# Performance work log

Measured on AMD Instinct MI355X. Metric: run time of the kernel, lower is better.

Reference implementation:

```python
"""One inference step of a one-layer hybrid autoregressive decoder, run for a prompt group and a sample group that share the same weights.

Layer (post-norm, DeepNorm residual scaling alpha=(2*DEPTH)^(1/4)):
  x <- LN1(alpha*x + 0.5*SwiGLU_a(x))            macaron half-step FFN before mixing
  x <- LN2(alpha*x + W_out[MLA(x) ; RWKV7(x)])   parallel head groups, one combined input projection
  x <- LN3(alpha*x + 0.5*SwiGLU_b(x))            macaron half-step FFN after mixing

Inputs:
  x_prompt    (BATCH, SEQ, D_MODEL)              positions 0..SEQ-1
  x_sample    (DEC_BATCH, DEC_SEQ, D_MODEL)      positions PAST_LEN..PAST_LEN+DEC_SEQ-1
  cache_ckv   (DEPTH, N_PHYS, PAGE_SIZE, KV_RANK)   paged MLA compressed latent (after its RMSNorm)
  cache_krope (DEPTH, N_PHYS, PAGE_SIZE, ROPE_DIM)  paged decoupled rotary key (already rotated)
  state_wkv   (DEPTH, DEC_BATCH, RW_HEADS, RW_HEAD_DIM, RW_HEAD_DIM)  RWKV-7 matrix state [value, key]
  state_shift (DEPTH, DEC_BATCH, RW_COLS)        previous token's RWKV-group projection (token-shift buffer)
  page_table  (DEC_BATCH, N_PAGES) int32, N_PAGES = PAST_LEN // PAGE_SIZE, N_PHYS = 1.25 * DEC_BATCH * N_PAGES
  followed by the layer weights (leading DEPTH axis).

Output tuple:
  y_prompt     (BATCH, SEQ, D_MODEL)
  y_sample     (DEC_BATCH, DEC_SEQ, D_MODEL)
  ckv_prompt   (DEPTH, BATCH, SEQ, KV_RANK)       new latent rows
  krope_prompt (DEPTH, BATCH, SEQ, ROPE_DIM)      new rotary key rows
  wkv_prompt   (DEPTH, BATCH, RW_HEADS, RW_HEAD_DIM, RW_HEAD_DIM)
  shift_prompt (DEPTH, BATCH, RW_COLS)
  ckv_sample   (DEPTH, DEC_BATCH, DEC_SEQ, KV_RANK)
  krope_sample (DEPTH, DEC_BATCH, DEC_SEQ, ROPE_DIM)
  wkv_sample   (DEPTH, DEC_BATCH, RW_HEADS, RW_HEAD_DIM, RW_HEAD_DIM)
  shift_sample (DEPTH, DEC_BATCH, RW_COLS)
"""
import functools
import jax
import jax.numpy as jnp
from jax import lax

D_MODEL = 1024
BATCH = 4
SEQ = 8192
DEPTH = 1
DEC_BATCH = 128
DEC_SEQ = 8
PAST_LEN = 16384
PAGE_SIZE = 128

MLA_HEADS = 8
MLA_NOPE = 64
ROPE_DIM = 32
MLA_V = 64
Q_RANK = 256
KV_RANK = 128
RW_HEADS = 8
RW_HEAD_DIM = 64
RW_DIM = RW_HEADS * RW_HEAD_DIM
D_WLORA = 64
D_ALORA = 64
D_GLORA = 128
RW_COLS = 3 * RW_DIM + D_WLORA + D_ALORA + D_GLORA
D_MIX = MLA_HEADS * MLA_V + RW_DIM
IN_COLS = Q_RANK + KV_RANK + ROPE_DIM + RW_COLS
D_FF = 2816
ROPE_BASE = 10000.0
Q_BLOCK = 128
SM_SCALE = (MLA_NOPE + ROPE_DIM) ** -0.5
ALPHA = (2 * DEPTH) ** 0.25
BETA = (8 * DEPTH) ** -0.25
NEG = -1e30
LN_EPS = 1e-5
RMS_EPS = 1e-6
GN_EPS = 64e-5


def _layernorm(x, g, b):
    xf = x.astype(jnp.float32)
    mu = jnp.mean(xf, -1, keepdims=True)
    var = jnp.mean(jnp.square(xf - mu), -1, keepdims=True)
    return ((xf - mu) * lax.rsqrt(var + LN_EPS) * g + b).astype(x.dtype)


def _rmsnorm(x, g):
    xf = x.astype(jnp.float32)
    return (xf * lax.rsqrt(jnp.mean(jnp.square(xf), -1, keepdims=True) + RMS_EPS) * g).astype(x.dtype)


def _swiglu(x, w_gate, w_up, w_down):
    return (jax.nn.silu(x @ w_gate) * (x @ w_up)) @ w_down


def _rope_tables(pos):
    inv = ROPE_BASE ** (-jnp.arange(0, ROPE_DIM, 2, dtype=jnp.float32) / ROPE_DIM)
    ang = pos[:, None] * inv[None, :]
    return jnp.cos(ang), jnp.sin(ang)


def _rope(x, cos, sin):
    xf = x.astype(jnp.float32)
    x1, x2 = jnp.split(xf, 2, axis=-1)
    return jnp.concatenate([x1 * cos - x2 * sin, x1 * sin + x2 * cos], axis=-1).astype(x.dtype)


def _mla_scores(q_lat, q_rope, ckv, krope):
    return (jnp.einsum('bqhr,bkr->bhqk', q_lat, ckv)
            + jnp.einsum('bqhp,bkp->bhqk', q_rope, krope)) * SM_SCALE


def _prompt_attend(q_lat, q_rope, ckv, krope):
    B, S, H, R = q_lat.shape
    qb = min(Q_BLOCK, S)
    nb = S // qb
    ckv_f = ckv.astype(jnp.float32)
    kr_f = krope.astype(jnp.float32)
    ql = q_lat.astype(jnp.float32).reshape(B, nb, qb, H, R).transpose(1, 0, 2, 3, 4)
    qr = q_rope.astype(jnp.float32).reshape(B, nb, qb, H, ROPE_DIM).transpose(1, 0, 2, 3, 4)
    kpos = jnp.arange(S)

    def block(args):
        i, q_i, qr_i = args
        qpos = i * qb + jnp.arange(qb)
        s = _mla_scores(q_i, qr_i, ckv_f, kr_f)
        s = jnp.where((qpos[:, None] >= kpos[None, :])[None, None], s, NEG)
        p = jax.nn.softmax(s, axis=-1)
        return jnp.einsum('bhqk,bkr->bqhr', p, ckv_f)

    o = lax.map(block, (jnp.arange(nb), ql, qr))
    return o.transpose(1, 0, 2, 3, 4).reshape(B, S, H, R).astype(q_lat.dtype)


def _online_update(carry, s, vals):
    m, l, acc = carry
    m_new = jnp.maximum(m, jnp.max(s, axis=-1))
    corr = jnp.exp(m - m_new)
    p = jnp.exp(s - m_new[..., None])
    l = l * corr + jnp.sum(p, axis=-1)
    acc = acc * corr[..., None] + jnp.einsum('bhqk,bkr->bhqr', p, vals)
    return (m_new, l, acc)


def _sample_attend(q_lat, q_rope, ckv_new, kr_new, cache_ckv, cache_krope, page_table):
    B, Q, H, R = q_lat.shape
    qf = q_lat.astype(jnp.float32)
    qr = q_rope.astype(jnp.float32)
    init = (jnp.full((B, H, Q), NEG, jnp.float32), jnp.zeros((B, H, Q), jnp.float32),
            jnp.zeros((B, H, Q, R), jnp.float32))

    def body(carry, pages):
        ckv_b = cache_ckv[pages].astype(jnp.float32)
        kr_b = cache_krope[pages].astype(jnp.float32)
        return _online_update(carry, _mla_scores(qf, qr, ckv_b, kr_b), ckv_b), None

    carry, _ = lax.scan(body, init, page_table.T)
    cn = ckv_new.astype(jnp.float32)
    s = _mla_scores(qf, qr, cn, kr_new.astype(jnp.float32))
    s = jnp.where(jnp.tril(jnp.ones((Q, Q), bool))[None, None], s, NEG)
    m, l, acc = _online_update(carry, s, cn)
    return (acc / l[..., None]).transpose(0, 2, 1, 3).astype(q_lat.dtype)


def _rwkv7_recurrence(state0, r, decay, k, v, a, b):
    def step(S, inp):
        r_t, w_t, k_t, v_t, a_t, b_t = inp
        sa = jnp.einsum('bhvk,bhk->bhv', S, a_t)
        S = S * w_t[:, :, None, :] + sa[..., None] * b_t[:, :, None, :] + v_t[..., None] * k_t[:, :, None, :]
        return S, jnp.einsum('bhvk,bhk->bhv', S, r_t)

    xs = tuple(jnp.moveaxis(t, 1, 0) for t in (r, decay, k, v, a, b))
    S, ys = lax.scan(step, state0, xs)
    return S, jnp.moveaxis(ys, 0, 1)


def _token_mixer(x, pos, shift_buf, wkv0, attend, w_in, q_norm_g, w_uq, kv_norm_g, w_uk, w_uv,
                 shift_mu, w0, w_lora_up, a0, a_lora_up, g_lora_up, k_k, k_a, r_k, lnx_g, lnx_b, w_out):
    B, S, _ = x.shape
    proj = x @ w_in
    c_q, c_kv, k_rope, rw = jnp.split(proj, [Q_RANK, Q_RANK + KV_RANK, Q_RANK + KV_RANK + ROPE_DIM], axis=-1)
    q = jnp.einsum('bsc,chd->bshd', _rmsnorm(c_q, q_norm_g), w_uq)
    q_nope, q_rope = q[..., :MLA_NOPE], q[..., MLA_NOPE:]
    ckv = _rmsnorm(c_kv, kv_norm_g)
    cos, sin = _rope_tables(pos)
    q_rope = _rope(q_rope, cos[:, None], sin[:, None])
    k_rope = _rope(k_rope, cos, sin)
    q_lat = jnp.einsum('bshn,rhn->bshr', q_nope, w_uk)
    o_lat = attend(q_lat, q_rope, ckv, k_rope)
    y_mla = jnp.einsum('bshr,rhv->bshv', o_lat, w_uv).reshape(B, S, MLA_HEADS * MLA_V)
    prev = jnp.concatenate([shift_buf[:, None].astype(rw.dtype), rw[:, :-1]], axis=1)
    rws = (rw + (prev - rw) * shift_mu).astype(jnp.float32)
    r, k, v, dw, da, dg = jnp.split(rws, [RW_DIM, 2 * RW_DIM, 3 * RW_DIM, 3 * RW_DIM + D_WLORA,
                                          3 * RW_DIM + D_WLORA + D_ALORA], axis=-1)
    w = -jax.nn.softplus(-(w0 + jnp.tanh(dw) @ w_lora_up)) - 0.5
    decay = jnp.exp(-jnp.exp(w))
    a = jax.nn.sigmoid(a0 + da @ a_lora_up)
    g = jax.nn.sigmoid(dg) @ g_lora_up

    def heads(t):
        return t.reshape(B, S, RW_HEADS, RW_HEAD_DIM)

    kk = heads(k * k_k)
    kk = kk / jnp.maximum(jnp.sqrt(jnp.sum(jnp.square(kk), -1, keepdims=True)), 1e-12)
    k = k * (1.0 + (a - 1.0) * k_a)
    r_h, k_h, v_h, a_h = heads(r), heads(k), heads(v), heads(a)
    wkv, o = _rwkv7_recurrence(wkv0.astype(jnp.float32), r_h, heads(decay), k_h, v_h, -kk, kk * a_h)
    mu = jnp.mean(o, -1, keepdims=True)
    var = jnp.mean(jnp.square(o - mu), -1, keepdims=True)
    o = (o - mu) * lax.rsqrt(var + GN_EPS) * lnx_g.reshape(RW_HEADS, RW_HEAD_DIM) + lnx_b.reshape(RW_HEADS, RW_HEAD_DIM)
    o = o + jnp.sum(r_h * k_h * r_k, axis=-1, keepdims=True) * v_h
    y_rw = (o.reshape(B, S, RW_DIM) * g).astype(x.dtype)
    y = jnp.concatenate([y_mla, y_rw], axis=-1) @ w_out
    return y, ckv, k_rope, wkv, rw[:, -1]


def _layer(x, pos, shift_buf, wkv0, attend, lp, mp):
    x = _layernorm(ALPHA * x + 0.5 * _swiglu(x, lp['ffa_w_gate'], lp['ffa_w_up'], lp['ffa_w_down']),
                   lp['ln1_g'], lp['ln1_b'])
    m, ckv, kr, wkv, buf = _token_mixer(x, pos, shift_buf, wkv0, attend, **mp)
    x = _layernorm(ALPHA * x + m, lp['ln2_g'], lp['ln2_b'])
    x = _layernorm(ALPHA * x + 0.5 * _swiglu(x, lp['ffb_w_gate'], lp['ffb_w_up'], lp['ffb_w_down']),
                   lp['ln3_g'], lp['ln3_b'])
    return x, ckv, kr, wkv, buf


def setup_inputs(seed: int = 0) -> dict:
    key = jax.random.key(seed)
    ks = iter(jax.random.split(key, 48))
    f32 = jnp.float32

    def nrm(shape, scale):
        return jax.random.normal(next(ks), shape, f32) * scale

    def gain(shape):
        return 1.0 + nrm(shape, 0.05)

    def bias(shape):
        return nrm(shape, 0.02)

    L = DEPTH
    n_pages = PAST_LEN // PAGE_SIZE
    n_used = DEC_BATCH * n_pages
    n_phys = n_used + n_used // 4
    page_table = jax.random.permutation(next(ks), n_phys)[:n_used].reshape(DEC_BATCH, n_pages).astype(jnp.int32)
    return {
        'x_prompt': nrm((BATCH, SEQ, D_MODEL), 1.0),
        'x_sample': nrm((DEC_BATCH, DEC_SEQ, D_MODEL), 1.0),
        'cache_ckv': nrm((L, n_phys, PAGE_SIZE, KV_RANK), 1.0),
        'cache_krope': nrm((L, n_phys, PAGE_SIZE, ROPE_DIM), 1.0),
        'state_wkv': nrm((L, DEC_BATCH, RW_HEADS, RW_HEAD_DIM, RW_HEAD_DIM), 0.3),
        'state_shift': nrm((L, DEC_BATCH, RW_COLS), 1.0),
        'page_table': page_table,
        'ln1_g': gain((L, D_MODEL)),
        'ln1_b': bias((L, D_MODEL)),
        'ffa_w_gate': nrm((L, D_MODEL, D_FF), D_MODEL ** -0.5),
        'ffa_w_up': nrm((L, D_MODEL, D_FF), D_MODEL ** -0.5),
        'ffa_w_down': nrm((L, D_FF, D_MODEL), BETA * D_FF ** -0.5),
        'w_in': nrm((L, D_MODEL, IN_COLS), D_MODEL ** -0.5),
        'q_norm_g': gain((L, Q_RANK)),
        'w_uq': nrm((L, Q_RANK, MLA_HEADS, MLA_NOPE + ROPE_DIM), Q_RANK ** -0.5),
        'kv_norm_g': gain((L, KV_RANK)),
        'w_uk': nrm((L, KV_RANK, MLA_HEADS, MLA_NOPE), KV_RANK ** -0.5),
        'w_uv': nrm((L, KV_RANK, MLA_HEADS, MLA_V), KV_RANK ** -0.5),
        'shift_mu': jax.random.uniform(next(ks), (L, RW_COLS), f32),
        'w0': -1.0 + nrm((L, RW_DIM), 0.5),
        'w_lora_up': nrm((L, D_WLORA, RW_DIM), D_WLORA ** -0.5),
        'a0': nrm((L, RW_DIM), 0.1),
        'a_lora_up': nrm((L, D_ALORA, RW_DIM), D_ALORA ** -0.5),
        'g_lora_up': nrm((L, D_GLORA, RW_DIM), D_GLORA ** -0.5),
        'k_k': 0.85 + nrm((L, RW_DIM), 0.05),
        'k_a': 1.0 + nrm((L, RW_DIM), 0.05),
        'r_k': nrm((L, RW_HEADS, RW_HEAD_DIM), 0.1),
        'lnx_g': gain((L, RW_DIM)),
        'lnx_b': bias((L, RW_DIM)),
        'w_out': nrm((L, D_MIX, D_MODEL), BETA * D_MIX ** -0.5),
        'ln2_g': gain((L, D_MODEL)),
        'ln2_b': bias((L, D_MODEL)),
        'ffb_w_gate': nrm((L, D_MODEL, D_FF), D_MODEL ** -0.5),
        'ffb_w_up': nrm((L, D_MODEL, D_FF), D_MODEL ** -0.5),
        'ffb_w_down': nrm((L, D_FF, D_MODEL), BETA * D_FF ** -0.5),
        'ln3_g': gain((L, D_MODEL)),
        'ln3_b': bias((L, D_MODEL)),
    }


def reference(x_prompt, x_sample, cache_ckv, cache_krope, state_wkv, state_shift, page_table,
              ln1_g, ln1_b, ffa_w_gate, ffa_w_up, ffa_w_down, w_in, q_norm_g, w_uq, kv_norm_g, w_uk, w_uv,
              shift_mu, w0, w_lora_up, a0, a_lora_up, g_lora_up, k_k, k_a, r_k, lnx_g, lnx_b, w_out,
              ln2_g, ln2_b, ffb_w_gate, ffb_w_up, ffb_w_down, ln3_g, ln3_b):
    past_len = page_table.shape[1] * cache_ckv.shape[2]
    pos_p = jnp.arange(x_prompt.shape[1], dtype=jnp.float32)
    pos_s = jnp.arange(x_sample.shape[1], dtype=jnp.float32) + float(past_len)
    bp = x_prompt.shape[0]
    xp, xs = x_prompt, x_sample
    ckv_p, kr_p, wkv_p, sh_p = [], [], [], []
    ckv_s, kr_s, wkv_s, sh_s = [], [], [], []
    for l in range(DEPTH):
        lp = dict(ln1_g=ln1_g[l], ln1_b=ln1_b[l], ffa_w_gate=ffa_w_gate[l], ffa_w_up=ffa_w_up[l],
                  ffa_w_down=ffa_w_down[l], ln2_g=ln2_g[l], ln2_b=ln2_b[l], ffb_w_gate=ffb_w_gate[l],
                  ffb_w_up=ffb_w_up[l], ffb_w_down=ffb_w_down[l], ln3_g=ln3_g[l], ln3_b=ln3_b[l])
        mp = dict(w_in=w_in[l], q_norm_g=q_norm_g[l], w_uq=w_uq[l], kv_norm_g=kv_norm_g[l], w_uk=w_uk[l],
                  w_uv=w_uv[l], shift_mu=shift_mu[l], w0=w0[l], w_lora_up=w_lora_up[l], a0=a0[l],
                  a_lora_up=a_lora_up[l], g_lora_up=g_lora_up[l], k_k=k_k[l], k_a=k_a[l], r_k=r_k[l],
                  lnx_g=lnx_g[l], lnx_b=lnx_b[l], w_out=w_out[l])
        buf0 = jnp.zeros((bp, RW_COLS), xp.dtype)
        wkv0 = jnp.zeros((bp, RW_HEADS, RW_HEAD_DIM, RW_HEAD_DIM), jnp.float32)
        xp, c1, k1, s1, b1 = _layer(xp, pos_p, buf0, wkv0, _prompt_attend, lp, mp)
        attend_s = functools.partial(_sample_attend, cache_ckv=cache_ckv[l], cache_krope=cache_krope[l],
                                     page_table=page_table)
        xs, c2, k2, s2, b2 = _layer(xs, pos_s, state_shift[l], state_wkv[l], attend_s, lp, mp)
        ckv_p.append(c1); kr_p.append(k1); wkv_p.append(s1); sh_p.append(b1)
        ckv_s.append(c2); kr_s.append(k2); wkv_s.append(s2); sh_s.append(b2)
    return (xp, xs, jnp.stack(ckv_p), jnp.stack(kr_p), jnp.stack(wkv_p), jnp.stack(sh_p),
            jnp.stack(ckv_s), jnp.stack(kr_s), jnp.stack(wkv_s), jnp.stack(sh_s))
```

## Files before the change

### kernel.hip

```cpp
#include <hip/hip_runtime.h>
#include <cstdio>
#include <cstdint>
namespace pg8 {
#define PG8_LAS __attribute__((address_space(3)))
typedef unsigned short bf16_t;
typedef short bf16x8 __attribute__((ext_vector_type(8)));
typedef float f32x4 __attribute__((ext_vector_type(4)));
typedef unsigned u32x4 __attribute__((ext_vector_type(4)));
constexpr int BM = 256, BK = 64, HALF = 128, HTB = HALF * BK * 2  , STAGE_BYTES = 8 * HTB, NXCD = 8, WGM = 8;

__host__ __device__ __forceinline__ int lds_byte(int r, int c) { const int st = (r >> 4) * 2 + (c >> 5), rr = r & 15, cc = c & 31, ob = rr * 64 + cc * 2; return st * 1024 + (ob ^ (((ob >> 9) & 1) << 5)); }
__host__ __device__ __forceinline__ void stage_rc(int b, int& R, int& C) { const int st = b / 1024, sb = b % 1024, swz = sb ^ (((sb >> 9) & 1) << 5); R = (st >> 1) * 16 + swz / 64; C = (st & 1) * 32 + (swz % 64) / 2; }
__host__ __device__ __forceinline__ int perm32(int rho) { const int n = rho >> 4, i = rho & 15; return 8 * (i >> 2) + 4 * n + (i & 3); }

struct Unit { int pm, pn, pk; };
struct Gemm { const bf16_t* A; const bf16_t* Bt; int M, N, K, ld; };

struct StaticOrder {
    int nM, nN, nwg, G, c;
    __host__ __device__ void init(int M, int N, int G_, int c_) { nM = M / BM; nN = N / BM; nwg = nM * nN; G = G_; c = c_; }
    __host__ __device__ bool next(int i, Unit& u) const {
        const long L = (long)i * G + c; if (L >= nwg) return false;
        int wgid = (int)L; { const int q = nwg / NXCD, r = nwg % NXCD, xcd = wgid % NXCD, off = wgid / NXCD; wgid = (xcd < r ? xcd * (q + 1) : r * (q + 1) + (xcd - r) * q) + off; }
        const int nig = WGM * nN, gid = wgid / nig, fm = gid * WGM, gsz = (nM - fm) < WGM ? (nM - fm) : WGM;
        u.pm = fm + ((wgid % nig) % gsz); u.pn = (wgid % nig) / gsz; u.pk = 0; return true;
    }
    __device__ __forceinline__ void a_ready(const Unit&) const {}
    __device__ __forceinline__ void done(const Unit&) const {}
};
struct SplitOrder {
    int nM, nN, nK, pm0, G, c;
    __host__ __device__ void init(int nM_, int nN_, int nK_, int pm0_, int G_, int c_) { nM = nM_; nN = nN_; nK = nK_; pm0 = pm0_; G = G_; c = c_; }
    __host__ __device__ bool next(int i, Unit& u) const {
        const int L = i * G + c; if (L >= nM * nN * nK) return false;
        const int per = nM * nN, r = L % per; u.pk = L / per; u.pm = pm0 + r / nN; u.pn = r % nN; return true;
    }
    __device__ __forceinline__ void a_ready(const Unit&) const {}
    __device__ __forceinline__ void done(const Unit&) const {}
};
__device__ __forceinline__ unsigned cvt_pk_bf16(float lo, float hi) { unsigned r; asm volatile("v_cvt_pk_bf16_f32 %0, %1, %2" : "=v"(r) : "v"(lo), "v"(hi)); return r; }
__device__ __forceinline__ float silu_mul(float g, float u) { const float e = __builtin_amdgcn_exp2f(-1.4426950408889634f * g); return g * __builtin_amdgcn_rcpf(1.0f + e) * u; }

struct EpiSwiGLU {
    static constexpr bool PERM = true, AFTER_DRAIN = false;
    bf16_t* O; int ldo;
    __device__ __forceinline__ void operator()(const f32x4 (&acc)[2][2][4][2], const Unit& u, int wr, int wc, int fr, int fq) const {
        const int row0 = u.pm * BM + wr * 64 + fr, col0 = u.pn * HALF + wc * 32 + 8 * fq;
#pragma unroll
        for (int ai = 0; ai < 2; ++ai)
#pragma unroll
            for (int m = 0; m < 4; ++m) {
                bf16_t* rowp = O + (size_t)(row0 + ai * HALF + m * 16) * ldo + col0;
                const f32x4 g0 = acc[ai][0][m][0], g1 = acc[ai][0][m][1], u0 = acc[ai][1][m][0], u1 = acc[ai][1][m][1];
                u32x4 w;
                w.x = cvt_pk_bf16(silu_mul(g0[0], u0[0]), silu_mul(g0[1], u0[1])); w.y = cvt_pk_bf16(silu_mul(g0[2], u0[2]), silu_mul(g0[3], u0[3]));
                w.z = cvt_pk_bf16(silu_mul(g1[0], u1[0]), silu_mul(g1[1], u1[1])); w.w = cvt_pk_bf16(silu_mul(g1[2], u1[2]), silu_mul(g1[3], u1[3]));
                *(u32x4*)rowp = w;
            }
    }
};
struct EpiResid {
    static constexpr bool PERM = false, AFTER_DRAIN = false;
    const float* base0; const float* base1; int split; float* Z; int ldc; float alpha, sc;
    __device__ __forceinline__ void operator()(const f32x4 (&acc)[2][2][4][2], const Unit& u, int wr, int wc, int fr, int fq) const {
        const int row0 = u.pm * BM + wr * 64 + fr, col0 = u.pn * BM + wc * 32 + 4 * fq;
        const float* bp = (u.pm * BM < split) ? base0 : base1 - (size_t)split * ldc;
#pragma unroll
        for (int ai = 0; ai < 2; ++ai)
#pragma unroll
            for (int m = 0; m < 4; ++m) {
                const size_t off = (size_t)(row0 + ai * HALF + m * 16) * ldc + col0;
#pragma unroll
                for (int bj = 0; bj < 2; ++bj)
#pragma unroll
                    for (int n = 0; n < 2; ++n) { const size_t o = off + bj * HALF + n * 16; const f32x4 b = *(const f32x4*)(bp + o); *(f32x4*)(Z + o) = b * alpha + acc[ai][bj][m][n] * sc; }
            }
    }
};
struct EpiF32 {
    static constexpr bool PERM = false, AFTER_DRAIN = false;
    float* O; int ldc;
    __device__ __forceinline__ void operator()(const f32x4 (&acc)[2][2][4][2], const Unit& u, int wr, int wc, int fr, int fq) const {
        const int row0 = u.pm * BM + wr * 64 + fr, col0 = u.pn * BM + wc * 32 + 4 * fq;
#pragma unroll
        for (int ai = 0; ai < 2; ++ai)
#pragma unroll
            for (int m = 0; m < 4; ++m) {
                const size_t off = (size_t)(row0 + ai * HALF + m * 16) * ldc + col0;
#pragma unroll
                for (int bj = 0; bj < 2; ++bj)
#pragma unroll
                    for (int n = 0; n < 2; ++n) *(f32x4*)(O + off + bj * HALF + n * 16) = acc[ai][bj][m][n];
            }
    }
};
struct EpiPart {
    static constexpr bool PERM = false, AFTER_DRAIN = false;
    float* O; int ldc; int row0; size_t pstride;
    __device__ __forceinline__ void operator()(const f32x4 (&acc)[2][2][4][2], const Unit& u, int wr, int wc, int fr, int fq) const {
        const int rowb = u.pm * BM - row0 + wr * 64 + fr, col0 = u.pn * BM + wc * 32 + 4 * fq; float* Ob = O + (size_t)u.pk * pstride;
#pragma unroll
        for (int ai = 0; ai < 2; ++ai)
#pragma unroll
            for (int m = 0; m < 4; ++m) {
                const size_t off = (size_t)(rowb + ai * HALF + m * 16) * ldc + col0;
#pragma unroll
                for (int bj = 0; bj < 2; ++bj)
#pragma unroll
                    for (int n = 0; n < 2; ++n) *(f32x4*)(Ob + off + bj * HALF + n * 16) = acc[ai][bj][m][n];
            }
    }
};
struct EpiQ {
    static constexpr bool PERM = true, AFTER_DRAIN = false;
    bf16_t* Q; const float* cosT; const float* sinT; float qscale;
    __device__ __forceinline__ void operator()(const f32x4 (&acc)[2][2][4][2], const Unit& u, int wr, int wc, int fr, int fq) const {
        const int row0 = u.pm * BM + wr * 64 + fr;
        if (u.pn < 4) {
#pragma unroll
            for (int ai = 0; ai < 2; ++ai)
#pragma unroll
                for (int m = 0; m < 4; ++m) {
                    const int row = row0 + ai * HALF + m * 16;
#pragma unroll
                    for (int bj = 0; bj < 2; ++bj) {
                        bf16_t* p = Q + (size_t)row * 1280 + (2 * u.pn + bj) * 160 + wc * 32 + 8 * fq;
                        const f32x4 v0 = acc[ai][bj][m][0] * qscale, v1 = acc[ai][bj][m][1] * qscale;
                        u32x4 w; w.x = cvt_pk_bf16(v0[0], v0[1]); w.y = cvt_pk_bf16(v0[2], v0[3]); w.z = cvt_pk_bf16(v1[0], v1[1]); w.w = cvt_pk_bf16(v1[2], v1[3]);
                        *(u32x4*)p = w;
                    }
                }
        } else {
#pragma unroll
            for (int ai = 0; ai < 2; ++ai)
#pragma unroll
                for (int m = 0; m < 4; ++m) {
                    const int row = row0 + ai * HALF + m * 16;
                    const int tix = row < 32768 ? (row & 8191) : 8192 + ((row - 32768) & 7);
                    const f32x4 c = *(const f32x4*)(cosT + tix * 16 + 4 * fq), s = *(const f32x4*)(sinT + tix * 16 + 4 * fq);
#pragma unroll
                    for (int bj = 0; bj < 2; ++bj) {
                        bf16_t* p = Q + (size_t)row * 1280 + (4 * bj + wc) * 160 + 128 + 8 * fq;
                        const f32x4 v0 = acc[ai][bj][m][0], v1 = acc[ai][bj][m][1];
                        u32x4 w;
                        w.x = cvt_pk_bf16((v0[0] * c[0] - v0[1] * s[0]) * qscale, (v0[0] * s[0] + v0[1] * c[0]) * qscale);
                        w.y = cvt_pk_bf16((v0[2] * c[1] - v0[3] * s[1]) * qscale, (v0[2] * s[1] + v0[3] * c[1]) * qscale);
                        w.z = cvt_pk_bf16((v1[0] * c[2] - v1[1] * s[2]) * qscale, (v1[0] * s[2] + v1[1] * c[2]) * qscale);
                        w.w = cvt_pk_bf16((v1[2] * c[3] - v1[3] * s[3]) * qscale, (v1[2] * s[3] + v1[3] * c[3]) * qscale);
                        *(u32x4*)p = w;
                    }
                }
        }
    }
};
template <class Epi, class Sched, bool ALIGN_EPI = false, bool SP2 = false>
__device__ __forceinline__ void gemm_phase(PG8_LAS unsigned char* lds, const Gemm g, const Sched& S, const Epi& E) {
    const int tid = threadIdx.x, wid = __builtin_amdgcn_readfirstlane(tid >> 6), lane = tid & 63, wr = wid >> 2, wc = wid & 3, fr = lane & 15, fq = lane >> 4;
    const int K = g.K, LD = g.ld ? g.ld : g.K, nt = K / BK;
    unsigned voffA[2], voffB[2];
#pragma unroll
    for (int i = 0; i < 2; ++i) { int R, C; stage_rc(tid * 16 + i * 8192, R, C); const int Rb = Epi::PERM ? ((R & ~31) + perm32(R & 31)) : R;
        voffA[i] = (unsigned)(R * LD + C) * 2u; voffB[i] = (unsigned)(Rb * LD + C) * 2u; }
    const size_t kstep = (size_t)(BK * 2);
    const size_t hstep = (size_t)HALF * LD * 2;
    const size_t tstep = 2 * hstep;
    const unsigned ldsw = (unsigned)wid * 1024u;
    const int aoff = lds_byte(wr * 64 + fr, fq * 8), boff = lds_byte(wc * 32 + fr, fq * 8);
#define PG8_SA(b, h) (((b) * 2 + (h)) * HTB)
#define PG8_SB(b, h) ((4 + (b) * 2 + (h)) * HTB)
#define PG8_STAGE(bufoff, gbase, voff) do { _Pragma("unroll") for (int _i = 0; _i < 2; ++_i) \
        __builtin_amdgcn_global_load_lds((const unsigned*)((const char*)(gbase) + (voff)[_i]), (PG8_LAS unsigned*)(lds + (bufoff) + ldsw + _i * 8192), 16, 0, 0); } while (0)
#define PG8_LDA(dst, b, h) do { _Pragma("unroll") for (int m = 0; m < 4; ++m) _Pragma("unroll") for (int k = 0; k < 2; ++k) dst[m][k] = *(const PG8_LAS bf16x8*)(lds + PG8_SA(b, h) + aoff + m * 2048 + k * 1024); } while (0)
#define PG8_LDB(dst, b, h) do { _Pragma("unroll") for (int n = 0; n < 2; ++n) _Pragma("unroll") for (int k = 0; k < 2; ++k) dst[n][k] = *(const PG8_LAS bf16x8*)(lds + PG8_SB(b, h) + boff + n * 2048 + k * 1024); } while (0)
#define PG8_MMA(ai, bj, At, Bt) do { __builtin_amdgcn_s_setprio(1); _Pragma("unroll") for (int m = 0; m < 4; ++m) _Pragma("unroll") for (int n = 0; n < 2; ++n) _Pragma("unroll") for (int k = 0; k < 2; ++k) \
        acc[ai][bj][m][n] = __builtin_amdgcn_mfma_f32_16x16x32_bf16(Bt[n][k], At[m][k], acc[ai][bj][m][n], 0, 0, 0); __builtin_amdgcn_s_setprio(0); } while (0)
#define PG8_WAIT_V(n) asm volatile("s_waitcnt vmcnt(" #n ")" ::: "memory")
#define PG8_WAIT_L(n) asm volatile("s_waitcnt lgkmcnt(" #n ")" ::: "memory")
#define PG8_BAR __builtin_amdgcn_s_barrier()
#define PG8_SCHED __builtin_amdgcn_sched_barrier(0)
    Unit cur, nxt; int ui = 0;
    if (!S.next(0, cur)) return;
    f32x4 acc[2][2][4][2];
#pragma unroll
    for (int a = 0; a < 2; ++a)
#pragma unroll
        for (int b = 0; b < 2; ++b)
#pragma unroll
            for (int m = 0; m < 4; ++m)
#pragma unroll
                for (int n = 0; n < 2; ++n) acc[a][b][m][n] = (f32x4){0.f, 0.f, 0.f, 0.f};
    bf16x8 At[4][2], B0[2][2], B1[2][2];
    const size_t sstep = (size_t)K * 2;
    const char* cA = (const char*)g.A + (size_t)cur.pm * tstep + (size_t)cur.pk * sstep; const char* cB = (const char*)g.Bt + (size_t)cur.pn * tstep + (size_t)cur.pk * sstep;
    S.a_ready(cur);
    if constexpr (SP2) {
        PG8_STAGE(PG8_SB(0, 0), cB, voffB); PG8_STAGE(PG8_SB(0, 1), cB + hstep, voffB); PG8_STAGE(PG8_SA(0, 0), cA, voffA); PG8_STAGE(PG8_SA(0, 1), cA + hstep, voffA);
        if (wr == 1) PG8_BAR;
        PG8_WAIT_V(2); PG8_BAR;
        PG8_STAGE(PG8_SB(1, 0), cB + kstep, voffB); PG8_STAGE(PG8_SA(1, 0), cA + kstep, voffA); PG8_STAGE(PG8_SB(1, 1), cB + hstep + kstep, voffB);
        PG8_WAIT_V(6); PG8_BAR;
    } else {
        PG8_STAGE(PG8_SB(0, 0), cB, voffB); PG8_STAGE(PG8_SA(0, 0), cA, voffA); PG8_STAGE(PG8_SB(0, 1), cB + hstep, voffB); PG8_STAGE(PG8_SA(0, 1), cA + hstep, voffA);
        if (wr == 1) PG8_BAR;
        PG8_WAIT_V(4); PG8_BAR;
        PG8_STAGE(PG8_SB(1, 0), cB + kstep, voffB); PG8_STAGE(PG8_SA(1, 0), cA + kstep, voffA); PG8_STAGE(PG8_SB(1, 1), cB + hstep + kstep, voffB);
        PG8_WAIT_V(6); PG8_BAR;
    }
    for (;;) {
        const bool has_next = S.next(ui + 1, nxt);
        const char* nA = has_next ? (const char*)g.A + (size_t)nxt.pm * tstep + (size_t)nxt.pk * sstep : cA; const char* nB = has_next ? (const char*)g.Bt + (size_t)nxt.pn * tstep + (size_t)nxt.pk * sstep : cB;
        for (int t = 0; t < nt; t += 2) {
            const bool last = (t == nt - 2);
            const char* a1 = cA + (size_t)(t + 1) * kstep;
            const char* a2 = last ? nA : cA + (size_t)(t + 2) * kstep; const char* b2 = last ? nB : cB + (size_t)(t + 2) * kstep;
            const char* a3 = a2 + kstep; const char* b3 = b2 + kstep;
            if (last && has_next) S.a_ready(nxt);
            if constexpr (SP2) {
            PG8_LDB(B0, 0, 0); PG8_LDB(B1, 0, 1); PG8_SCHED; PG8_LDA(At, 0, 0); PG8_STAGE(PG8_SA(1, 1), a1 + hstep, voffA);
            PG8_WAIT_V(8); PG8_WAIT_L(0); PG8_BAR; PG8_MMA(0, 0, At, B0); PG8_MMA(0, 1, At, B1); PG8_BAR; PG8_SCHED;
            PG8_LDA(At, 0, 1); PG8_STAGE(PG8_SB(0, 0), b2, voffB); PG8_STAGE(PG8_SB(0, 1), b2 + hstep, voffB); PG8_STAGE(PG8_SA(0, 0), a2, voffA);
            PG8_WAIT_V(8); PG8_WAIT_L(0); PG8_BAR; PG8_MMA(1, 0, At, B0); PG8_MMA(1, 1, At, B1); PG8_BAR; PG8_SCHED;
            PG8_LDB(B0, 1, 0); PG8_LDB(B1, 1, 1); PG8_SCHED; PG8_LDA(At, 1, 0); PG8_STAGE(PG8_SA(0, 1), a2 + hstep, voffA);
            PG8_WAIT_V(8); PG8_WAIT_L(0); PG8_BAR; PG8_MMA(0, 0, At, B0); PG8_MMA(0, 1, At, B1); PG8_BAR; PG8_SCHED;
            PG8_LDA(At, 1, 1); PG8_STAGE(PG8_SB(1, 0), b3, voffB); PG8_STAGE(PG8_SB(1, 1), b3 + hstep, voffB); PG8_STAGE(PG8_SA(1, 0), a3, voffA);
            PG8_WAIT_V(8); PG8_WAIT_L(0); PG8_BAR; PG8_MMA(1, 0, At, B0); PG8_MMA(1, 1, At, B1); PG8_BAR; PG8_SCHED;
            } else {
            PG8_LDB(B0, 0, 0); PG8_SCHED; PG8_LDA(At, 0, 0); PG8_STAGE(PG8_SA(1, 1), a1 + hstep, voffA);
            PG8_WAIT_L(8); PG8_BAR; PG8_WAIT_L(0); PG8_MMA(0, 0, At, B0); PG8_BAR; PG8_SCHED;
            PG8_LDB(B1, 0, 1); PG8_STAGE(PG8_SB(0, 0), b2, voffB);
            PG8_BAR; PG8_WAIT_L(0); PG8_MMA(0, 1, At, B1); PG8_BAR;
            PG8_LDA(At, 0, 1); PG8_STAGE(PG8_SA(0, 0), a2, voffA);
            PG8_BAR; PG8_WAIT_L(0); PG8_MMA(1, 0, At, B0); PG8_BAR; PG8_SCHED;
            PG8_STAGE(PG8_SB(0, 1), b2 + hstep, voffB);
            PG8_WAIT_V(6); PG8_BAR; PG8_MMA(1, 1, At, B1); PG8_BAR;
            PG8_LDB(B0, 1, 0); PG8_SCHED; PG8_LDA(At, 1, 0); PG8_STAGE(PG8_SA(0, 1), a2 + hstep, voffA);
            PG8_WAIT_L(8); PG8_BAR; PG8_WAIT_L(0); PG8_MMA(0, 0, At, B0); PG8_BAR; PG8_SCHED;
            PG8_LDB(B1, 1, 1); PG8_STAGE(PG8_SB(1, 0), b3, voffB);
            PG8_BAR; PG8_WAIT_L(0); PG8_MMA(0, 1, At, B1); PG8_BAR;
            PG8_LDA(At, 1, 1); PG8_STAGE(PG8_SA(1, 0), a3, voffA);
            PG8_BAR; PG8_WAIT_L(0); PG8_MMA(1, 0, At, B0); PG8_BAR; PG8_SCHED;
            PG8_STAGE(PG8_SB(1, 1), b3 + hstep, voffB);
            PG8_WAIT_V(6); PG8_BAR; PG8_MMA(1, 1, At, B1); PG8_BAR;
            }
        }
        if constexpr (ALIGN_EPI) { if (wr == 0) PG8_BAR; }
        if constexpr (!Epi::AFTER_DRAIN) { E(acc, cur, wr, wc, fr, fq); S.done(cur); }
        if (!has_next) break;
#pragma unroll
        for (int a = 0; a < 2; ++a)
#pragma unroll
            for (int b = 0; b < 2; ++b)
#pragma unroll
                for (int m = 0; m < 4; ++m)
#pragma unroll
                    for (int n = 0; n < 2; ++n) acc[a][b][m][n] = (f32x4){0.f, 0.f, 0.f, 0.f};
        cur = nxt; cA = nA; cB = nB; ++ui;
        if constexpr (ALIGN_EPI) { if (wr == 1) PG8_BAR; }
    }
    PG8_WAIT_V(0);
    if constexpr (!ALIGN_EPI) { if (wr == 0) PG8_BAR; }
    PG8_BAR;
    if constexpr (Epi::AFTER_DRAIN) { E.fused(acc, cur, wr, wc, fr, fq, lds, wid, lane); S.done(cur); }
#undef PG8_SA
#undef PG8_SB
#undef PG8_STAGE
#undef PG8_LDA
#undef PG8_LDB
#undef PG8_MMA
#undef PG8_WAIT_V
#undef PG8_WAIT_L
#undef PG8_BAR
#undef PG8_SCHED
}
}
constexpr int NWAVES = 8;
constexpr int DM = 1024, SEQ = 8192, NB = 4, DB = 128, DS = 8, FF = 2816;
constexpr int MP = NB * SEQ, MS = DB * DS, M = MP + MS;
constexpr int QR = 256, KVR = 128, RD = 32, RWC = 1792, INC = 2208, INP = 2304, RWD = 512;
constexpr int NPAGE = 128, PAGE = 128;
constexpr float ALPHA = 1.189207115002721f;
constexpr float QSCALE = 0.10206207261596577f * 1.4426950408889634f;
constexpr float LN_EPS = 1e-5f, RMS_EPS = 1e-6f, GN_EPS = 64e-5f;
constexpr size_t O_YP = 0, O_YS = 33554432, O_CKVP = 34603008, O_KRP = 38797312, O_WKVP = 39845888, O_SHP = 39976960,
                 O_CKVS = 39984128, O_KRS = 40115200, O_WKVS = 40147968, O_SHS = 44342272, O_END = 44571648;
constexpr size_t MiB = 1u << 20;
constexpr size_t WS_CTL = 0, CTL_ZERO_BYTES = 1 * MiB;
constexpr size_t WS_WGUA = 2 * MiB, WS_WDA = 13 * MiB, WS_WGUB = 19 * MiB, WS_WDB = 30 * MiB, WS_WIN = 36 * MiB, WS_WQ = 41 * MiB, WS_WO = 42 * MiB, WS_WL = 45 * MiB, WS_ROPE = 46 * MiB;
constexpr size_t WS_XNB = 48 * MiB, WS_HB = 114 * MiB, WS_Z = 296 * MiB, WS_X1 = 428 * MiB, WS_X2 = 560 * MiB, WS_PROJ = 692 * MiB, WS_CQN = 989 * MiB, WS_QB = 1006 * MiB;
constexpr size_t WS_CKVB = 1089 * MiB, WS_KRB = 1098 * MiB, WS_RKV = 1101 * MiB, WS_LA = 1299 * MiB, WS_LO = 1316 * MiB, WS_SC5 = 1514 * MiB, WS_G = 1844 * MiB, WS_SCAL = 1910 * MiB;
constexpr size_t WS_Y = 1915 * MiB, WS_OM = 1981 * MiB, WS_PO = 2080 * MiB, WS_PML = 2112 * MiB, WS_PART = 2113 * MiB, WS_OPS = 2161 * MiB, WS_G15 = 2321 * MiB, WS_END = 2325 * MiB;
constexpr int ROPE_N = 8200;
constexpr int CW_TMO = 0, CW_QHEAD = 64, CW_BAR = 4096;
constexpr int RING_OFF = 0, RING_BYTES = 131072, LDSCTL_OFF = RING_BYTES, MISC_OFF = LDSCTL_OFF + 320, LDS_BYTES = 147456;

#define GAS __attribute__((address_space(1)))
#define LAS __attribute__((address_space(3)))
typedef unsigned short bf16;
typedef unsigned v4u __attribute__((ext_vector_type(4)));
typedef unsigned v2u __attribute__((ext_vector_type(2)));
typedef float f32x4 __attribute__((ext_vector_type(4)));
typedef float f32x2 __attribute__((ext_vector_type(2)));
typedef short bf16x8 __attribute__((ext_vector_type(8)));
typedef short s16x4 __attribute__((ext_vector_type(4)));
typedef float f32x16 __attribute__((ext_vector_type(16)));
typedef GAS unsigned gu32;
#define RLX_AGENT __ATOMIC_RELAXED, __HIP_MEMORY_SCOPE_AGENT
#define DI __device__ __forceinline__
DI unsigned f2bf(float f) { unsigned u = __builtin_bit_cast(unsigned, f); return (u + 0x7fffu + ((u >> 16) & 1u)) >> 16; }
DI unsigned pk2(float lo, float hi) { return f2bf(lo) | (f2bf(hi) << 16); }
DI float wave_sum(float v) {
#pragma unroll
    for (int o = 1; o < 64; o <<= 1) v += __shfl_xor(v, o);
    return v;
}
#define XB_TMO      128
#define XB_XCNT(j)  (256  + 64 * (j))
#define XB_XSUB(j)  (1280 + 64 * (j))
#define XB_XGEN(j)  (2304 + 64 * (j))
#define XB_TOP      3328
#define XB_TOPGEN   3392
#define XCD_BAR_WORDS 3456
#define XB_SPIN_CAP (1u << 18)

__device__ __forceinline__ unsigned xb_ld(unsigned* p)              { return __hip_atomic_load(p, __ATOMIC_RELAXED, __HIP_MEMORY_SCOPE_AGENT); }
__device__ __forceinline__ unsigned xb_add(unsigned* p, unsigned v) { return __hip_atomic_fetch_add(p, v, __ATOMIC_RELAXED, __HIP_MEMORY_SCOPE_AGENT); }
__device__ __forceinline__ unsigned xb_xcc_id() { return (unsigned)__builtin_amdgcn_s_getreg((3 << 11) | 20) & 0xFu; }
#define XB_SPIN(cond, bar) do { unsigned _sp = 0; while (cond) { __builtin_amdgcn_s_sleep(1); \
    if ((++_sp & 255u) == 0u) { if (xb_ld(&(bar)[XB_TMO])) break; if (_sp > XB_SPIN_CAP) { atomicAdd(&(bar)[XB_TMO], 1u); break; } } } } while (0)

struct XcdBarrier {
    unsigned* bar; unsigned x;
    volatile LAS unsigned* st;
};

__device__ __forceinline__ XcdBarrier xcd_barrier_post(unsigned* bar, volatile LAS unsigned* st) {
    XcdBarrier b; b.bar = bar; b.x = xb_xcc_id(); b.st = st;
    if (threadIdx.x == 0) (void)xb_add(&bar[XB_XCNT(b.x)], 1u);
    return b;
}
__device__ __forceinline__ void xcd_barrier_complete(unsigned* bar, unsigned x, unsigned& nloc, unsigned& nx) {
    const unsigned G = gridDim.x * gridDim.y * gridDim.z;
    unsigned sum, cnt, mine, sp = 0u;
    for (;;) {
        sum = 0u; cnt = 0u; mine = 0u;
#pragma unroll
        for (unsigned j = 0; j < 16; ++j) { const unsigned c = xb_ld(&bar[XB_XCNT(j)]); sum += c; cnt += (c > 0u) ? 1u : 0u; mine = (j == x) ? c : mine; }
        if (sum == G) break;
        __builtin_amdgcn_s_sleep(1);
        if ((++sp & 255u) == 0u) { if (xb_ld(&bar[XB_TMO])) break; if (sp > XB_SPIN_CAP) { atomicAdd(&bar[XB_TMO], 1u); break; } }
    }
    nloc = mine > 0u ? mine : 1u; nx = cnt > 0u ? cnt : 1u;
}

__device__ __forceinline__ void xcd_barrier(const XcdBarrier& b) {
    asm volatile("s_waitcnt vmcnt(0)" ::: "memory");
    __syncthreads();
    if (threadIdx.x == 0) {
        unsigned* bar = b.bar;
        __builtin_amdgcn_s_waitcnt(0);
        unsigned nloc = b.st[0], nx = b.st[1];
        if (nloc == 0u) { xcd_barrier_complete(bar, b.x, nloc, nx); b.st[0] = nloc; b.st[1] = nx; }
        const unsigned old = xb_add(&bar[XB_XSUB(b.x)], 1u);
        const unsigned gen = old / nloc;
        if (old + 1u == (gen + 1u) * nloc) {
            __builtin_amdgcn_fence(__ATOMIC_RELEASE, "agent");
            asm volatile("s_waitcnt vmcnt(0)" ::: "memory");
            const unsigned og = xb_add(&bar[XB_TOP], 1u);
            const unsigned tg = og / nx;
            if (og + 1u == (tg + 1u) * nx) xb_add(&bar[XB_TOPGEN], 1u);
            else XB_SPIN(xb_ld(&bar[XB_TOPGEN]) == tg, bar);
            __builtin_amdgcn_fence(__ATOMIC_ACQUIRE, "agent");
            xb_add(&bar[XB_XGEN(b.x)], 1u);
            asm volatile("s_waitcnt vmcnt(0)" ::: "memory");
        } else {
            XB_SPIN(xb_ld(&bar[XB_XGEN(b.x)]) == gen, bar);
            __builtin_amdgcn_fence(__ATOMIC_ACQUIRE, "agent");
            asm volatile("s_waitcnt vmcnt(0)" ::: "memory");
        }
    }
    __syncthreads();
}
DI void p0_transpose_item(const float* W, int K, int N, bf16* WT, int kb, int nb, int drow0, LAS float* scr, int lane) {
    const int k0 = 64 * kb, n0 = 32 * nb;
#pragma unroll 8
    for (int i = 0; i < 32; ++i) { const int kk = 2 * i + (lane >> 5); scr[kk * 33 + (lane & 31)] = W[(size_t)(k0 + kk) * N + n0 + (lane & 31)]; }
    asm volatile("s_waitcnt lgkmcnt(0)" ::: "memory");
    const int c = lane & 7;
#pragma unroll
    for (int j = 0; j < 4; ++j) { const int n = (lane >> 3) + 8 * j; const LAS float* s = scr + (8 * c) * 33 + n;
        v4u o; o.x = pk2(s[0 * 33], s[1 * 33]); o.y = pk2(s[2 * 33], s[3 * 33]); o.z = pk2(s[4 * 33], s[5 * 33]); o.w = pk2(s[6 * 33], s[7 * 33]);
        *(GAS v4u*)(WT + (size_t)(drow0 + n) * K + k0 + 8 * c) = o; }
    asm volatile("s_waitcnt lgkmcnt(0)" ::: "memory");
}
DI int gu_row(int n, int up) { return 256 * (n >> 7) + (n & 127) + (up ? 128 : 0); }

DI void sincos_d(double r, double& s, double& c) {
    const double z = r * r;
    double ps = -9.18368986379554601e-29; ps = ps * z + 6.44695028438447359e-26; ps = ps * z - 3.86817017063068413e-23; ps = ps * z + 1.95729410633912626e-20; ps = ps * z - 8.22063524662432950e-18;
    ps = ps * z + 2.81145725434552060e-15; ps = ps * z - 7.64716373181981641e-13; ps = ps * z + 1.60590438368216133e-10; ps = ps * z - 2.50521083854417202e-08; ps = ps * z + 2.75573192239858925e-06;
    ps = ps * z - 1.98412698412698413e-04; ps = ps * z + 8.33333333333333322e-03; ps = ps * z - 1.66666666666666657e-01; ps = ps * z + 1.0; s = ps * r;
    double pc = 3.27988923706983776e-30; pc = pc * z - 2.47959626322479759e-27; pc = pc * z + 1.61173757109611839e-24; pc = pc * z - 8.89679139245057408e-22; pc = pc * z + 4.11031762331216484e-19;
    pc = pc * z - 1.56192069685862253e-16; pc = pc * z + 4.77947733238738525e-14; pc = pc * z - 1.14707455977297245e-11; pc = pc * z + 2.08767569878681002e-09; pc = pc * z - 2.75573192239858883e-07;
    pc = pc * z + 2.48015873015873016e-05; pc = pc * z - 1.38888888888888894e-03; pc = pc * z + 4.16666666666666644e-02; pc = pc * z - 0.5; pc = pc * z + 1.0; c = pc;
}

struct Args { const float* in[37]; float* out; unsigned char* ws; int ph_lo, ph_hi; };
static_assert(sizeof(Args) == 37 * 8 + 8 + 8 + 8, "Args has no padding");
typedef const __attribute__((address_space(4))) Args Ptrs;
DI Ptrs* args_here() { Ptrs* p = (Ptrs*)__builtin_amdgcn_kernarg_segment_ptr(); asm volatile("" : "+s"(p)); return p; }

DI void p0_prologue(const Ptrs& P, LAS unsigned char* lds, int gw, int NGW, int wave, int lane) {
    unsigned char* ws = P.ws;
    LAS float* scr = (LAS float*)(lds + RING_OFF + wave * 16384);
    constexpr int I_GU = (DM / 64) * (FF / 32), I_D = (FF / 64) * (DM / 32), I_IN = (DM / 64) * (INC / 32);
    constexpr int NITEMS = 6 * I_GU + I_IN;
    for (int it = gw; it < NITEMS; it += NGW) {
        int r = it;
        if (r < 4 * I_GU) {
            const int which = r / I_GU; r -= which * I_GU; const int nblk = FF / 32, kb = r / nblk, nb = r % nblk;
            const float* W = which == 0 ? P.in[9] : which == 1 ? P.in[10] : which == 2 ? P.in[32] : P.in[33];
            bf16* WT = (bf16*)(ws + (which < 2 ? WS_WGUA : WS_WGUB));
            p0_transpose_item(W, DM, FF, WT, kb, nb, gu_row(32 * nb, which & 1), scr, lane); continue; }
        r -= 4 * I_GU;
        if (r < 2 * I_D) { const int which = r / I_D; r -= which * I_D; const int nblk = DM / 32, kb = r / nblk, nb = r % nblk;
            p0_transpose_item(which ? P.in[34] : P.in[11], FF, DM, (bf16*)(ws + (which ? WS_WDB : WS_WDA)), kb, nb, 32 * nb, scr, lane); continue; }
        r -= 2 * I_D;
        { const int nblk = INC / 32, kb = r / nblk, nb = r % nblk; p0_transpose_item(P.in[12], DM, INC, (bf16*)(ws + WS_WIN), kb, nb, 32 * nb, scr, lane); }
    }
    const int gt = gw * 64 + lane, NGT = NGW * 64;
    { GAS v4u* z = (GAS v4u*)(ws + WS_WIN + (size_t)INC * DM * 2); for (int i = gt; i < (INP - INC) * DM * 2 / 16; i += NGT) z[i] = (v4u){0u, 0u, 0u, 0u}; }
    { bf16* WL = (bf16*)(ws + WS_WL); const float* wl = P.in[20]; const float* al = P.in[22]; const float* gl = P.in[23];
      for (int i = gt; i < 1536 * 256; i += NGT) { const int n = i >> 8, k = i & 255; float v = 0.f;
          if (n < 512) { if (k < 64) v = wl[k * 512 + n]; }
          else if (n < 1024) { if (k >= 64 && k < 128) v = al[(k - 64) * 512 + (n - 512)]; }
          else { if (k >= 128) v = gl[(k - 128) * 512 + (n - 1024)]; }
          WL[i] = (bf16)f2bf(v); } }
    { bf16* WQ = (bf16*)(ws + WS_WQ); const float* uq = P.in[14]; const float* uk = P.in[16];
      for (int i = gt; i < 1280 * 256; i += NGT) { const int n = i >> 8, c = i & 255; float v;
          if (n < 1024) { const int hd = n >> 7, r = n & 127; const float* a = uq + c * 768 + hd * 96; const float* b = uk + r * 512 + hd * 64; float s = 0.f;
              for (int j = 0; j < 64; ++j) s += a[j] * b[j]; v = s; }
          else { const int hd = (n - 1024) >> 5, cp = (n - 1024) & 31, p = (cp >> 1) + 16 * (cp & 1); v = uq[c * 768 + hd * 96 + 64 + p]; }
          WQ[i] = (bf16)f2bf(v); } }
    { bf16* WO = (bf16*)(ws + WS_WO); const float* uv = P.in[17]; const float* wo = P.in[29];
      for (int i = gt; i < 1536 * 1024; i += NGT) { const int k = i >> 10, n = i & 1023; float v;
          if (k < 1024) { const int hd = k >> 7, r = k & 127; const float* a = uv + r * 512 + hd * 64; const float* b = wo + (size_t)(hd * 64) * 1024 + n; float s = 0.f;
              for (int j = 0; j < 64; ++j) s += a[j] * b[(size_t)j * 1024]; v = s; }
          else v = wo[(size_t)(512 + k - 1024) * 1024 + n];
          WO[(size_t)n * 1536 + k] = (bf16)f2bf(v); } }
    { float* ct = (float*)(ws + WS_ROPE); float* st = ct + ROPE_N * 16;
      for (int i = gt; i < ROPE_N * 16; i += NGT) { const int tix = i >> 4, f = i & 15; const double pos = (double)(tix < 8192 ? tix : 16384 + (tix - 8192));
          double inv = 1.0; for (int q = 0; q < f; ++q) inv *= 0.5623413251903491;
          const double ang = pos * inv; const double kq = __builtin_rint(ang * 0.15915494309189535); const double r = __builtin_fma(-kq, 6.283185307179586, ang) - kq * 2.4492935982947064e-16;
          double s, c; sincos_d(r, s, c); ct[i] = (float)c; st[i] = (float)s; } }
    { bf16* XNB = (bf16*)(ws + WS_XNB);
      for (int m = gw; m < M; m += NGW) { const float* xr = m < MP ? P.in[0] + (size_t)m * DM : P.in[1] + (size_t)(m - MP) * DM;
          const GAS f32x4* x4 = (const GAS f32x4*)xr + lane; GAS v2u* o = (GAS v2u*)(XNB + (size_t)m * DM) + lane;
#pragma unroll
          for (int j = 0; j < 4; ++j) { const f32x4 v = x4[64 * j]; o[64 * j] = (v2u){pk2(v.x, v.y), pk2(v.z, v.w)}; } } }
}

DI void ln_phase(const float* Z, const float* g, const float* b, float* Xf, bf16* Xb, const float* part, int nk, const float* sbase, float alpha, float sc, int gw, int NGW, int lane) {
    f32x4 gv[4], bv[4];
#pragma unroll
    for (int j = 0; j < 4; ++j) { gv[j] = ((const GAS f32x4*)g)[lane + 64 * j]; bv[j] = ((const GAS f32x4*)b)[lane + 64 * j]; }
    for (int m = gw; m < M; m += NGW) {
        f32x4 v[4]; float s = 0.f;
        if (m < MP) {
            const GAS f32x4* zr = (const GAS f32x4*)(Z + (size_t)m * DM) + lane;
#pragma unroll
            for (int j = 0; j < 4; ++j) v[j] = zr[64 * j];
        } else {
            const GAS f32x4* br = (const GAS f32x4*)(sbase + (size_t)(m - MP) * DM) + lane; f32x4 a[4];
#pragma unroll
            for (int j = 0; j < 4; ++j) { v[j] = br[64 * j] * alpha; a[j] = (f32x4){0.f, 0.f, 0.f, 0.f}; }
            for (int k = 0; k < nk; ++k) { const GAS f32x4* pr = (const GAS f32x4*)(part + ((size_t)k * MS + (m - MP)) * DM) + lane;
#pragma unroll
                for (int j = 0; j < 4; ++j) a[j] += pr[64 * j]; }
#pragma unroll
            for (int j = 0; j < 4; ++j) v[j] += a[j] * sc;
        }
#pragma unroll
        for (int j = 0; j < 4; ++j) s += (v[j].x + v[j].y) + (v[j].z + v[j].w);
        const float mean = wave_sum(s) * (1.f / DM); float s2 = 0.f;
#pragma unroll
        for (int j = 0; j < 4; ++j) { v[j] = v[j] - mean; s2 += (v[j].x * v[j].x + v[j].y * v[j].y) + (v[j].z * v[j].z + v[j].w * v[j].w); }
        const float rstd = 1.f / sqrtf(wave_sum(s2) * (1.f / DM) + LN_EPS);
#pragma unroll
        for (int j = 0; j < 4; ++j) { v[j] = v[j] * rstd * gv[j] + bv[j]; }
        if (Xf) { GAS f32x4* o = (GAS f32x4*)(Xf + (size_t)m * DM) + lane;
#pragma unroll
            for (int j = 0; j < 4; ++j) o[64 * j] = v[j]; }
        if (Xb) { GAS v2u* o = (GAS v2u*)(Xb + (size_t)m * DM) + lane;
#pragma unroll
            for (int j = 0; j < 4; ++j) o[64 * j] = (v2u){pk2(v[j].x, v[j].y), pk2(v[j].z, v[j].w)}; }
    }
}

DI void prep_a(const Ptrs& P, int gw, int NGW, int lane) {
    unsigned char* ws = P.ws;
    const float* PROJ = (const float*)(ws + WS_PROJ);
    bf16* CQN = (bf16*)(ws + WS_CQN); bf16* CKVB = (bf16*)(ws + WS_CKVB); bf16* KRB = (bf16*)(ws + WS_KRB);
    float* RKV = (float*)(ws + WS_RKV); bf16* LA = (bf16*)(ws + WS_LA);
    const float* ct = (const float*)(ws + WS_ROPE); const float* st = ct + ROPE_N * 16;
    const float* qg = P.in[13]; const float* kg = P.in[15]; const float* mu = P.in[18]; const float* sshift = P.in[5];
    const f32x4 qg4 = ((const GAS f32x4*)qg)[lane]; const f32x2 kg2 = ((const GAS f32x2*)kg)[lane];
    f32x4 mu4[7];
#pragma unroll
    for (int i = 0; i < 7; ++i) mu4[i] = ((const GAS f32x4*)mu)[lane + 64 * i];
    for (int m = gw; m < M; m += NGW) {
        const bool samp = m >= MP; const int ms = m - MP;
        const int bb = samp ? (ms >> 3) : (m >> 13), t = samp ? (ms & 7) : (m & 8191), tix = samp ? 8192 + t : t;
        const float* pr = PROJ + (size_t)m * INP;
        { const f32x4 v = ((const GAS f32x4*)pr)[lane]; const float ss = wave_sum((v.x * v.x + v.y * v.y) + (v.z * v.z + v.w * v.w));
          const float rs = 1.f / sqrtf(ss * (1.f / QR) + RMS_EPS);
          ((GAS v2u*)(CQN + (size_t)m * QR))[lane] = (v2u){pk2(v.x * rs * qg4.x, v.y * rs * qg4.y), pk2(v.z * rs * qg4.z, v.w * rs * qg4.w)}; }
        { const f32x2 v = ((const GAS f32x2*)(pr + QR))[lane]; const float ss = wave_sum(v.x * v.x + v.y * v.y);
          const float rs = 1.f / sqrtf(ss * (1.f / KVR) + RMS_EPS); const float a = v.x * rs * kg2.x, b = v.y * rs * kg2.y;
          float* o = samp ? P.out + O_CKVS + (size_t)ms * KVR : P.out + O_CKVP + (size_t)m * KVR;
          ((GAS f32x2*)o)[lane] = (f32x2){a, b}; ((GAS unsigned*)(CKVB + (size_t)m * KVR))[lane] = pk2(a, b); }
        { const int l31 = lane & 31; const float v = pr[QR + KVR + l31]; const float pv = __shfl_xor(v, 16); const int p = lane & 15;
          const float c = ct[tix * 16 + p], s = st[tix * 16 + p];
          const float o = (l31 < 16) ? v * c - pv * s : pv * s + v * c;
          if (lane < 32) { float* op = samp ? P.out + O_KRS + (size_t)ms * RD : P.out + O_KRP + (size_t)m * RD; op[lane] = o; }
          const float ohi = __shfl_down(o, 16);
          if (lane < 16) ((GAS unsigned*)(KRB + (size_t)m * RD))[lane] = pk2(o, ohi); }
        { const GAS f32x4* rw4 = (const GAS f32x4*)(pr + (INC - RWC));
          const GAS f32x4* pv4 = (t == 0) ? (samp ? (const GAS f32x4*)(sshift + (size_t)bb * RWC) : (const GAS f32x4*)nullptr) : (const GAS f32x4*)(pr - INP + (INC - RWC));
          const bool last = samp ? (t == DS - 1) : (t == SEQ - 1);
          float* sh = samp ? P.out + O_SHS + (size_t)bb * RWC : P.out + O_SHP + (size_t)bb * RWC;
#pragma unroll
          for (int i = 0; i < 7; ++i) {
              const f32x4 r = rw4[lane + 64 * i]; const f32x4 pv = pv4 ? pv4[lane + 64 * i] : (f32x4){0.f, 0.f, 0.f, 0.f};
              const f32x4 x = r + (pv - r) * mu4[i];
              if (last) ((GAS f32x4*)sh)[lane + 64 * i] = r;
              if (i < 6) ((GAS f32x4*)(RKV + (size_t)m * 1536))[lane + 64 * i] = x;
              else { f32x4 y;
                  if (lane < 16) { for (int j = 0; j < 4; ++j) { const float e = __expf(2.f * x[j]); y[j] = 1.f - 2.f / (e + 1.f); } }
                  else if (lane < 32) y = x;
                  else { for (int j = 0; j < 4; ++j) y[j] = 1.f / (1.f + __expf(-x[j])); }
                  ((GAS v2u*)(LA + (size_t)m * 256))[lane] = (v2u){pk2(y.x, y.y), pk2(y.z, y.w)}; }
          } }
    }
}

DI float red8(float v) { v += __shfl_xor(v, 1); v += __shfl_xor(v, 2); v += __shfl_xor(v, 4); return v; }
DI void prep_c(const Ptrs& P, int gw, int NGW, int lane) {
    unsigned char* ws = P.ws;
    const float* RKV = (const float*)(ws + WS_RKV); const float* LO = (const float*)(ws + WS_LO);
    float* SC5 = (float*)(ws + WS_SC5); float* G = (float*)(ws + WS_G); float* SCAL = (float*)(ws + WS_SCAL);
    constexpr size_t ASZ = (size_t)M * RWD;
    const int c0 = lane * 8;
    float w0v[8], a0v[8], kkv[8], kav[8], rkv[8];
#pragma unroll
    for (int j = 0; j < 8; ++j) { w0v[j] = P.in[19][c0 + j]; a0v[j] = P.in[21][c0 + j]; kkv[j] = P.in[24][c0 + j]; kav[j] = P.in[25][c0 + j]; rkv[j] = P.in[26][c0 + j]; }
    for (int m = gw; m < M; m += NGW) {
        const float* rk = RKV + (size_t)m * 1536 + c0; const float* lo = LO + (size_t)m * 1536 + c0;
        float r[8], k[8], wl[8], al[8], gl[8];
        { const f32x4 a = ((const GAS f32x4*)rk)[0], b = ((const GAS f32x4*)rk)[1]; r[0]=a.x; r[1]=a.y; r[2]=a.z; r[3]=a.w; r[4]=b.x; r[5]=b.y; r[6]=b.z; r[7]=b.w; }
        { const f32x4 a = ((const GAS f32x4*)(rk + 512))[0], b = ((const GAS f32x4*)(rk + 512))[1]; k[0]=a.x; k[1]=a.y; k[2]=a.z; k[3]=a.w; k[4]=b.x; k[5]=b.y; k[6]=b.z; k[7]=b.w; }
        { const f32x4 a = ((const GAS f32x4*)lo)[0], b = ((const GAS f32x4*)lo)[1]; wl[0]=a.x; wl[1]=a.y; wl[2]=a.z; wl[3]=a.w; wl[4]=b.x; wl[5]=b.y; wl[6]=b.z; wl[7]=b.w; }
        { const f32x4 a = ((const GAS f32x4*)(lo + 512))[0], b = ((const GAS f32x4*)(lo + 512))[1]; al[0]=a.x; al[1]=a.y; al[2]=a.z; al[3]=a.w; al[4]=b.x; al[5]=b.y; al[6]=b.z; al[7]=b.w; }
        { const f32x4 a = ((const GAS f32x4*)(lo + 1024))[0], b = ((const GAS f32x4*)(lo + 1024))[1]; gl[0]=a.x; gl[1]=a.y; gl[2]=a.z; gl[3]=a.w; gl[4]=b.x; gl[5]=b.y; gl[6]=b.z; gl[7]=b.w; }
        float dec[8], av[8], kk[8], kp[8]; float nn = 0.f;
#pragma unroll
        for (int j = 0; j < 8; ++j) {
            const float z = -(w0v[j] + wl[j]);
            const float sp = fmaxf(z, 0.f) + log1pf(__expf(-fabsf(z)));
            const float w = -sp - 0.5f; dec[j] = __expf(-__expf(w));
            av[j] = 1.f / (1.f + __expf(-(a0v[j] + al[j])));
            kk[j] = k[j] * kkv[j]; nn += kk[j] * kk[j];
            kp[j] = k[j] * (1.f + (av[j] - 1.f) * kav[j]);
        }
        nn = red8(nn); const float inv = 1.f / fmaxf(sqrtf(nn), 1e-12f);
        float as[8], bs[8], wr[8]; float br = 0.f, kr = 0.f, bon = 0.f;
#pragma unroll
        for (int j = 0; j < 8; ++j) { const float kn = kk[j] * inv; as[j] = -kn; bs[j] = kn * av[j]; wr[j] = dec[j] * r[j]; br += bs[j] * r[j]; kr += kp[j] * r[j]; bon += r[j] * kp[j] * rkv[j]; }
        br = red8(br); kr = red8(kr); bon = red8(bon);
        float* o = SC5 + (size_t)m * RWD + c0;
        ((GAS f32x4*)o)[0] = (f32x4){as[0], as[1], as[2], as[3]}; ((GAS f32x4*)o)[1] = (f32x4){as[4], as[5], as[6], as[7]}; o += ASZ;
        ((GAS f32x4*)o)[0] = (f32x4){wr[0], wr[1], wr[2], wr[3]}; ((GAS f32x4*)o)[1] = (f32x4){wr[4], wr[5], wr[6], wr[7]}; o += ASZ;
        ((GAS f32x4*)o)[0] = (f32x4){dec[0], dec[1], dec[2], dec[3]}; ((GAS f32x4*)o)[1] = (f32x4){dec[4], dec[5], dec[6], dec[7]}; o += ASZ;
        ((GAS f32x4*)o)[0] = (f32x4){bs[0], bs[1], bs[2], bs[3]}; ((GAS f32x4*)o)[1] = (f32x4){bs[4], bs[5], bs[6], bs[7]}; o += ASZ;
        ((GAS f32x4*)o)[0] = (f32x4){kp[0], kp[1], kp[2], kp[3]}; ((GAS f32x4*)o)[1] = (f32x4){kp[4], kp[5], kp[6], kp[7]};
        float* go = G + (size_t)m * RWD + c0;
        ((GAS f32x4*)go)[0] = (f32x4){gl[0], gl[1], gl[2], gl[3]}; ((GAS f32x4*)go)[1] = (f32x4){gl[4], gl[5], gl[6], gl[7]};
        if ((lane & 7) == 0) ((GAS f32x4*)(SCAL + ((size_t)m * 8 + (lane >> 3)) * 4))[0] = (f32x4){br * 0.0625f, kr * 0.0625f, bon, 0.f};
    }
}

DI void post_phase(const Ptrs& P, int gw, int NGW, int lane) {
    unsigned char* ws = P.ws;
    bf16* OM = (bf16*)(ws + WS_OM);
    { const float* PO = (const float*)(ws + WS_PO); const float* PML = (const float*)(ws + WS_PML);
      for (int it = gw; it < DB * 64; it += NGW) { const int b = it >> 6, qr = it & 63;
          float mi[8], li[8]; float mx = -3.0e38f;
#pragma unroll
          for (int s = 0; s < 8; ++s) { const f32x2 ml = ((const GAS f32x2*)PML)[(size_t)(b * 8 + s) * 64 + qr]; mi[s] = ml.x; li[s] = ml.y; mx = fmaxf(mx, ml.x); }
          float L = 0.f; f32x2 acc = {0.f, 0.f};
#pragma unroll
          for (int s = 0; s < 8; ++s) { const float w = __builtin_amdgcn_exp2f(mi[s] - mx); L += li[s] * w;
              const f32x2 o = ((const GAS f32x2*)(PO + ((size_t)(b * 8 + s) * 64 + qr) * 128))[lane]; acc += o * w; }
          const float inv = 1.f / L; const int tq = qr >> 3, hd = qr & 7;
          ((GAS unsigned*)(OM + (size_t)(MP + b * 8 + tq) * 1536 + hd * 128))[lane] = pk2(acc.x * inv, acc.y * inv); } }
    { const float* Y = (const float*)(ws + WS_Y); const float* RKV = (const float*)(ws + WS_RKV); const float* G = (const float*)(ws + WS_G); const float* SCAL = (const float*)(ws + WS_SCAL);
      const int c0 = lane * 8; float lg[8], lb[8];
#pragma unroll
      for (int j = 0; j < 8; ++j) { lg[j] = P.in[27][c0 + j]; lb[j] = P.in[28][c0 + j]; }
      for (int m = gw; m < M; m += NGW) {
          float y[8], v[8], g[8];
          { const GAS f32x4* p = (const GAS f32x4*)(Y + (size_t)m * RWD + c0); const f32x4 a = p[0], b = p[1]; y[0]=a.x; y[1]=a.y; y[2]=a.z; y[3]=a.w; y[4]=b.x; y[5]=b.y; y[6]=b.z; y[7]=b.w; }
          { const GAS f32x4* p = (const GAS f32x4*)(RKV + (size_t)m * 1536 + 1024 + c0); const f32x4 a = p[0], b = p[1]; v[0]=a.x; v[1]=a.y; v[2]=a.z; v[3]=a.w; v[4]=b.x; v[5]=b.y; v[6]=b.z; v[7]=b.w; }
          { const GAS f32x4* p = (const GAS f32x4*)(G + (size_t)m * RWD + c0); const f32x4 a = p[0], b = p[1]; g[0]=a.x; g[1]=a.y; g[2]=a.z; g[3]=a.w; g[4]=b.x; g[5]=b.y; g[6]=b.z; g[7]=b.w; }
          const float bon = SCAL[((size_t)m * 8 + (lane >> 3)) * 4 + 2];
          float s = 0.f;
#pragma unroll
          for (int j = 0; j < 8; ++j) s += y[j];
          const float mean = red8(s) * (1.f / 64.f); float q = 0.f;
#pragma unroll
          for (int j = 0; j < 8; ++j) { y[j] -= mean; q += y[j] * y[j]; }
          const float rstd = 1.f / sqrtf(red8(q) * (1.f / 64.f) + GN_EPS);
          float o[8];
#pragma unroll
          for (int j = 0; j < 8; ++j) o[j] = (y[j] * rstd * lg[j] + lb[j] + bon * v[j]) * g[j];
          *(GAS v4u*)(OM + (size_t)m * 1536 + 1024 + c0) = (v4u){pk2(o[0], o[1]), pk2(o[2], o[3]), pk2(o[4], o[5]), pk2(o[6], o[7])};
      } }
}
namespace cs {
typedef float f4 __attribute__((ext_vector_type(4)));
DI unsigned cvtpk(float lo, float hi) { typedef float f2 __attribute__((ext_vector_type(2))); typedef __bf16 b2 __attribute__((ext_vector_type(2))); f2 v = {lo, hi}; b2 b = __builtin_convertvector(v, b2); return __builtin_bit_cast(unsigned, b); }
DI unsigned short cvt1(float x) { return (unsigned short)(cvtpk(x, 0.f) & 0xffffu); }
#define CS_MFMA(a, b, c) __builtin_amdgcn_mfma_f32_16x16x32_bf16((a), (b), (c), 0, 0, 0)
#define CS_LWAIT() asm volatile("s_waitcnt lgkmcnt(0)" ::: "memory")
constexpr int NCHUNK = SEQ / 16, NTASK = NB * 8 * NCHUNK;
constexpr int OPS_TASK = 10 * 1024;
constexpr int L_AT = 0, L_RT = 2048, L_BT = 4096, L_KT = 6144, L_BH = 8192, L_KH = 10240, L_AB = 12288, L_AK = 13312, L_RB = 14336, L_RK = 15360;

DI void chunk_prep(const float* SC5, const float* RKV, unsigned char* OPS, float* G15, LAS unsigned char* lds, int gw, int NGW, int wave, int lane) {
    constexpr size_t ASZ = (size_t)M * RWD;
    LAS unsigned char* base = lds + wave * 16384;
    const int d = lane, x = lane & 15, q = lane >> 4;
    for (int task = gw; task < NTASK; task += NGW) {
        const int chain = task / NCHUNK, c = task - chain * NCHUNK, bb = chain >> 3, hd = chain & 7;
        const size_t m0 = (size_t)bb * SEQ + (size_t)c * 16;
        float a[16], b[16], k[16], r[16]; float g = 1.f;
        {   float w[16];
#pragma unroll
            for (int t = 0; t < 16; ++t) { const size_t o = (m0 + t) * RWD + hd * 64 + d;
                a[t] = ((const GAS float*)SC5)[o]; w[t] = ((const GAS float*)SC5)[2 * ASZ + o]; b[t] = ((const GAS float*)SC5)[3 * ASZ + o]; k[t] = ((const GAS float*)SC5)[4 * ASZ + o]; r[t] = ((const GAS float*)RKV)[(m0 + t) * 1536 + hd * 64 + d]; }
#pragma unroll
            for (int t = 0; t < 16; ++t) { const float gm1 = g; g *= w[t]; const float inv = 1.0f / g; a[t] *= gm1; r[t] *= g; b[t] *= inv; k[t] *= inv; }
        }
        ((GAS float*)G15)[(size_t)task * 64 + d] = g;
#pragma unroll
        for (int t = 0; t < 16; ++t) {
            *(LAS unsigned short*)(base + L_AT + (t * 64 + d) * 2) = cvt1(a[t]); *(LAS unsigned short*)(base + L_RT + (t * 64 + d) * 2) = cvt1(r[t]);
            *(LAS unsigned short*)(base + L_BT + (t * 64 + d) * 2) = cvt1(b[t]); *(LAS unsigned short*)(base + L_KT + (t * 64 + d) * 2) = cvt1(k[t]); }
        { v4u h0, h1, k0, k1;
          h0.x = cvtpk(b[0] * g, b[1] * g); h0.y = cvtpk(b[2] * g, b[3] * g); h0.z = cvtpk(b[4] * g, b[5] * g); h0.w = cvtpk(b[6] * g, b[7] * g);
          h1.x = cvtpk(b[8] * g, b[9] * g); h1.y = cvtpk(b[10] * g, b[11] * g); h1.z = cvtpk(b[12] * g, b[13] * g); h1.w = cvtpk(b[14] * g, b[15] * g);
          k0.x = cvtpk(k[0] * g, k[1] * g); k0.y = cvtpk(k[2] * g, k[3] * g); k0.z = cvtpk(k[4] * g, k[5] * g); k0.w = cvtpk(k[6] * g, k[7] * g);
          k1.x = cvtpk(k[8] * g, k[9] * g); k1.y = cvtpk(k[10] * g, k[11] * g); k1.z = cvtpk(k[12] * g, k[13] * g); k1.w = cvtpk(k[14] * g, k[15] * g);
          *(LAS v4u*)(base + L_BH + d * 32) = h0; *(LAS v4u*)(base + L_BH + d * 32 + 16) = h1; *(LAS v4u*)(base + L_KH + d * 32) = k0; *(LAS v4u*)(base + L_KH + d * 32 + 16) = k1; }
        CS_LWAIT();
        { f4 gab = {0.f, 0.f, 0.f, 0.f}, gak = gab, grb = gab, grk = gab;
#pragma unroll
          for (int kb = 0; kb < 2; ++kb) { const int fo = (x * 64 + 32 * kb + 8 * q) * 2;
              const bf16x8 fa = *(const LAS bf16x8*)(base + L_AT + fo), fr = *(const LAS bf16x8*)(base + L_RT + fo), fb = *(const LAS bf16x8*)(base + L_BT + fo), fk = *(const LAS bf16x8*)(base + L_KT + fo);
              gab = CS_MFMA(fb, fa, gab); gak = CS_MFMA(fk, fa, gak); grb = CS_MFMA(fb, fr, grb); grk = CS_MFMA(fk, fr, grk); }
#pragma unroll
          for (int rr = 0; rr < 4; ++rr) { const int u = 4 * q + rr; if (!(u < x)) { gab[rr] = 0.f; gak[rr] = 0.f; } if (!(u <= x)) { grb[rr] = 0.f; grk[rr] = 0.f; } }
          const int go = (x * 16 + 4 * q) * 4;
          *(LAS f4*)(base + L_AB + go) = gab; *(LAS f4*)(base + L_AK + go) = gak; *(LAS f4*)(base + L_RB + go) = grb; *(LAS f4*)(base + L_RK + go) = grk; }
        CS_LWAIT();
        float mm[16];
#pragma unroll
        for (int t = 0; t < 16; ++t) mm[t] = *(const LAS float*)(base + L_AK + (t * 16 + x) * 4);
#pragma unroll
        for (int t = 1; t < 16; ++t) {
            float ab[16];
#pragma unroll
            for (int u4 = 0; u4 < 4; ++u4) if (4 * u4 < t) { const f4 v = *(const LAS f4*)(base + L_AB + (t * 16 + 4 * u4) * 4); ab[4 * u4] = v.x; ab[4 * u4 + 1] = v.y; ab[4 * u4 + 2] = v.z; ab[4 * u4 + 3] = v.w; }
#pragma unroll
            for (int u = 0; u < 16; ++u) if (u < t) { a[t] = fmaf(a[u], ab[u], a[t]); mm[t] = fmaf(mm[u], ab[u], mm[t]); }
        }
        CS_LWAIT();
#pragma unroll
        for (int t = 0; t < 16; ++t) { *(LAS unsigned short*)(base + L_AT + (t * 64 + d) * 2) = cvt1(a[t]); *(LAS float*)(base + L_AK + (t * 16 + x) * 4) = mm[t]; }
        CS_LWAIT();
        unsigned char* ob = OPS + (size_t)task * OPS_TASK + lane * 16;
#pragma unroll
        for (int kb = 0; kb < 2; ++kb) { const int fo = (x * 64 + 32 * kb + 4 * q) * 2;
            const v2u w0 = *(const LAS v2u*)(base + L_AT + fo), w1 = *(const LAS v2u*)(base + L_AT + fo + 32), r0 = *(const LAS v2u*)(base + L_RT + fo), r1 = *(const LAS v2u*)(base + L_RT + fo + 32);
            *(GAS v4u*)(ob + kb * 1024) = (v4u){w0.x, w0.y, w1.x, w1.y}; *(GAS v4u*)(ob + (3 + kb) * 1024) = (v4u){r0.x, r0.y, r1.x, r1.y}; }
        { const int go = (x * 16 + 4 * q) * 4; const f4 m2 = *(const LAS f4*)(base + L_AK + go), rb = *(const LAS f4*)(base + L_RB + go), rk = *(const LAS f4*)(base + L_RK + go);
          *(GAS v4u*)(ob + 2 * 1024) = (v4u){0u, 0u, cvtpk(m2.x, m2.y), cvtpk(m2.z, m2.w)};
          *(GAS v4u*)(ob + 5 * 1024) = (v4u){cvtpk(rb.x, rb.y), cvtpk(rb.z, rb.w), cvtpk(rk.x, rk.y), cvtpk(rk.z, rk.w)}; }
#pragma unroll
        for (int dt = 0; dt < 4; ++dt) { const int fo = ((16 * dt + x) * 16 + 4 * q) * 2; const v2u h = *(const LAS v2u*)(base + L_BH + fo), kk = *(const LAS v2u*)(base + L_KH + fo);
            *(GAS v4u*)(ob + (6 + dt) * 1024) = (v4u){h.x, h.y, kk.x, kk.y}; }
        CS_LWAIT();
    }
}

constexpr int CBUF = 16384, CNBUF = 5, C_YOFF = CNBUF * CBUF, C_YBUF = 16 * 64 * 4;
static_assert(C_YOFF + 2 * C_YBUF <= RING_BYTES, "chunked scan LDS map");
DI void cscan_item(LAS unsigned char* lds, const unsigned char* OPS, const float* G15, const float* RKV, float* Y, float* fin, int chain, int tid, int wave, int lane) {
    const int bb = chain >> 3, hd = chain & 7, i = lane & 15, q = lane >> 4, rowbase = 16 * (wave & 3);
    const bool comp = wave < 4;
    const size_t m0 = (size_t)bb * SEQ, task0 = (size_t)chain * NCHUNK;
    const char* sp[2]; unsigned sstr[2];
#pragma unroll
    for (int k2 = 0; k2 < 2; ++k2) { int slot = wave + 8 * k2; if (slot == 15) slot = 0;
        if (slot < 10) { sp[k2] = (const char*)(OPS + (task0 * 10 + slot) * 1024 + lane * 16); sstr[k2] = OPS_TASK; }
        else if (slot == 10) { sp[k2] = (const char*)(G15 + task0 * 64) + (lane & 15) * 16; sstr[k2] = 256; }
        else { sp[k2] = (const char*)(RKV + (m0 + 4 * (slot - 11) + (lane >> 4)) * 1536 + 1024 + hd * 64) + (lane & 15) * 16; sstr[k2] = 16 * 1536 * 4; } }
#define CS_DMA(c) do { const int cn_ = min((c), NCHUNK - 1); LAS unsigned char* db_ = lds + ((c) % CNBUF) * CBUF + wave * 1024; _Pragma("unroll") for (int k2 = 0; k2 < 2; ++k2) \
        __builtin_amdgcn_global_load_lds((const GAS unsigned*)(sp[k2] + (size_t)cn_ * sstr[k2]), (LAS unsigned*)(db_ + k2 * 8192), 16, 0, 0); } while (0)
#define CS_FLUSH(cc) do { const int t_ = (tid - 256) >> 4, c4_ = (tid - 256) & 15; \
        *(GAS f4*)(Y + (m0 + (size_t)(cc) * 16 + t_) * RWD + hd * 64 + 4 * c4_) = *(const LAS f4*)(lds + C_YOFF + ((cc) & 1) * C_YBUF + (t_ * 64 + 4 * c4_) * 4); } while (0)
    CS_DMA(0); CS_DMA(1); CS_DMA(2);
    asm volatile("s_waitcnt vmcnt(4) lgkmcnt(0)" ::: "memory"); __builtin_amdgcn_s_barrier(); asm volatile("" ::: "memory");
    f4 sacc[4];
#pragma unroll
    for (int dt = 0; dt < 4; ++dt) sacc[dt] = (f4){0.f, 0.f, 0.f, 0.f};
    for (int c = 0; c < NCHUNK; ++c) {
        CS_DMA(c + 3);
        if (comp) {
            const LAS unsigned char* buf = lds + (c % CNBUF) * CBUF;
            const LAS unsigned char* fb = buf + lane * 16;
            bf16x8 sb0, sb1;
            { v4u w; w.x = cvtpk(sacc[0].x, sacc[0].y); w.y = cvtpk(sacc[0].z, sacc[0].w); w.z = cvtpk(sacc[1].x, sacc[1].y); w.w = cvtpk(sacc[1].z, sacc[1].w); sb0 = __builtin_bit_cast(bf16x8, w);
              w.x = cvtpk(sacc[2].x, sacc[2].y); w.y = cvtpk(sacc[2].z, sacc[2].w); w.z = cvtpk(sacc[3].x, sacc[3].y); w.w = cvtpk(sacc[3].z, sacc[3].w); sb1 = __builtin_bit_cast(bf16x8, w); }
            const LAS float* vp = (const LAS float*)(buf + 11 * 1024) + (4 * q) * 64 + rowbase + i;
            const float v0 = vp[0], v1 = vp[64], v2 = vp[128], v3 = vp[192];
            const unsigned vlo = cvtpk(v0, v1), vhi = cvtpk(v2, v3);
            const bf16x8 uv0 = __builtin_bit_cast(bf16x8, (v4u){0u, 0u, vlo, vhi});
            f4 u = {0.f, 0.f, 0.f, 0.f};
            u = CS_MFMA(*(const LAS bf16x8*)(fb), sb0, u); u = CS_MFMA(*(const LAS bf16x8*)(fb + 1024), sb1, u); u = CS_MFMA(*(const LAS bf16x8*)(fb + 2048), uv0, u);
            const bf16x8 uv = __builtin_bit_cast(bf16x8, (v4u){cvtpk(u.x, u.y), cvtpk(u.z, u.w), vlo, vhi});
            f4 y = {0.f, 0.f, 0.f, 0.f};
            y = CS_MFMA(*(const LAS bf16x8*)(fb + 3072), sb0, y); y = CS_MFMA(*(const LAS bf16x8*)(fb + 4096), sb1, y); y = CS_MFMA(*(const LAS bf16x8*)(fb + 5120), uv, y);
            LAS float* yb = (LAS float*)(lds + C_YOFF + (c & 1) * C_YBUF) + (4 * q) * 64 + rowbase + i;
            yb[0] = y.x; yb[64] = y.y; yb[128] = y.z; yb[192] = y.w;
#pragma unroll
            for (int dt = 0; dt < 4; ++dt) { const f4 gg = *(const LAS f4*)(buf + 10 * 1024 + (16 * dt + 4 * q) * 4); sacc[dt] = CS_MFMA(*(const LAS bf16x8*)(fb + (6 + dt) * 1024), uv, sacc[dt] * gg); }
            asm volatile("s_waitcnt vmcnt(4) lgkmcnt(0)" ::: "memory");
        } else {
            if (c >= 1) CS_FLUSH(c - 1);
            if (c == 0) asm volatile("s_waitcnt vmcnt(4) lgkmcnt(0)" ::: "memory"); else if (c == 1) asm volatile("s_waitcnt vmcnt(5) lgkmcnt(0)" ::: "memory"); else asm volatile("s_waitcnt vmcnt(6) lgkmcnt(0)" ::: "memory");
        }
        __builtin_amdgcn_s_barrier(); asm volatile("" ::: "memory");
    }
    if (!comp) CS_FLUSH(NCHUNK - 1);
    else {
        float* fo = fin + (size_t)chain * 4096 + (size_t)(rowbase + i) * 64 + 4 * q;
#pragma unroll
        for (int dt = 0; dt < 4; ++dt) *(GAS f4*)(fo + 16 * dt) = sacc[dt];
    }
#undef CS_DMA
#undef CS_FLUSH
    asm volatile("s_waitcnt vmcnt(0) lgkmcnt(0)" ::: "memory"); __builtin_amdgcn_s_barrier(); asm volatile("" ::: "memory");
}
}
namespace att {
constexpr int KSTEP_B = 1152, SUB_BYTES = 10 * KSTEP_B;
DI unsigned img_off(unsigned row, unsigned ch) { return (unsigned)KSTEP_B * (ch >> 1) + 32u * row + 16u * ((ch & 1u) ^ ((row >> 3) & 1u)); }
DI unsigned kvmap(unsigned r) { return (r & ~12u) | ((r & 4u) << 1) | ((r & 8u) >> 1); }
DI unsigned row_base(unsigned lane) { const unsigned kr = kvmap(lane & 31u), h = lane >> 5; return 32u * kr + 16u * (h ^ ((kr >> 3) & 1u)); }
DI unsigned tr_base(unsigned lane) { const unsigned h = lane >> 5, blk = (lane >> 4) & 1u, q = (lane & 15u) >> 2, p = lane & 3u;
    return (unsigned)KSTEP_B * blk + 32u * (8u * h + q) + 16u * ((p >> 1) ^ h) + 8u * (p & 1u); }
DI unsigned cvtpk(float lo, float hi) { typedef float f2 __attribute__((ext_vector_type(2))); typedef __bf16 b2 __attribute__((ext_vector_type(2))); f2 v = {lo, hi}; b2 b = __builtin_convertvector(v, b2); return __builtin_bit_cast(unsigned, b); }
DI s16x4 vtr(const LAS unsigned char* p) { typedef short v4i16_t __attribute__((ext_vector_type(4))); return __builtin_bit_cast(s16x4, __builtin_amdgcn_ds_read_tr16_b64_v4i16((LAS v4i16_t*)p)); }
#define ATT_MFMA(a, b, c) __builtin_amdgcn_mfma_f32_32x32x16_bf16((a), (b), (c), 0, 0, 0)

constexpr float DEFER_THR = 8.0f;
DI float xhalf_max(float v) { auto rr = __builtin_amdgcn_permlane32_swap(__float_as_uint(v), __float_as_uint(v), false, false); return fmaxf(__uint_as_float(rr[0]), __uint_as_float(rr[1])); }
DI float xhalf_sum(float v) { auto rr = __builtin_amdgcn_permlane32_swap(__float_as_uint(v), __float_as_uint(v), false, false); return __uint_as_float(rr[0]) + __uint_as_float(rr[1]); }
DI bf16x8 pack8(const f32x16& x, int s) { v4u w; w.x = cvtpk(x[8 * s], x[8 * s + 1]); w.y = cvtpk(x[8 * s + 2], x[8 * s + 3]); w.z = cvtpk(x[8 * s + 4], x[8 * s + 5]); w.w = cvtpk(x[8 * s + 6], x[8 * s + 7]); return __builtin_bit_cast(bf16x8, w); }

template <bool MASK>
DI void subtile(const LAS unsigned char* img, const bf16x8 (&qf)[10], float& mrun, float& lrun, f32x16 (&o)[4], int lane, int qlim) {
    __builtin_amdgcn_sched_barrier(0);
    const unsigned h = lane >> 5;
    const LAS unsigned char* rb = img + row_base(lane); const LAS unsigned char* tb = img + tr_base(lane);
    f32x16 x;
#pragma unroll
    for (int i = 0; i < 16; ++i) x[i] = 0.f;
#pragma unroll
    for (int s = 0; s < 10; ++s) { const bf16x8 a = *(const LAS bf16x8*)(rb + KSTEP_B * s); x = ATT_MFMA(a, qf[s], x); }
    if (MASK) {
#pragma unroll
        for (int i = 0; i < 16; ++i) { const int kv = 16 * (i >> 3) + 8 * (int)h + (i & 7); if (kv > qlim) x[i] = -1e30f; }
    }
    float mx = x[0];
#pragma unroll
    for (int i = 1; i < 16; ++i) mx = fmaxf(mx, x[i]);
    mx = xhalf_max(mx);
    if (!__all(mx - mrun <= DEFER_THR)) {
        const float mn = fmaxf(mrun, mx), corr = __builtin_amdgcn_exp2f(mrun - mn); mrun = mn; lrun *= corr;
#pragma unroll
        for (int d = 0; d < 4; ++d)
#pragma unroll
            for (int i = 0; i < 16; ++i) o[d][i] *= corr;
    }
    float ls = 0.f;
#pragma unroll
    for (int i = 0; i < 16; ++i) { x[i] = __builtin_amdgcn_exp2f(x[i] - mrun); ls += x[i]; }
    lrun += ls;
    const bf16x8 pb0 = pack8(x, 0), pb1 = pack8(x, 1);
#pragma unroll
    for (int d = 0; d < 4; ++d) {
        { const s16x4 lo = vtr(tb + 2 * KSTEP_B * d), hi = vtr(tb + 2 * KSTEP_B * d + 128); o[d] = ATT_MFMA(__builtin_shufflevector(lo, hi, 0, 1, 2, 3, 4, 5, 6, 7), pb0, o[d]); }
        { const s16x4 lo = vtr(tb + 2 * KSTEP_B * d + 512), hi = vtr(tb + 2 * KSTEP_B * d + 512 + 128); o[d] = ATT_MFMA(__builtin_shufflevector(lo, hi, 0, 1, 2, 3, 4, 5, 6, 7), pb1, o[d]); }
    }
}
DI void tile64(const LAS unsigned char* img, const bf16x8 (&qf)[10], float& mrun, float& lrun, f32x16 (&o)[4], int lane) {
    __builtin_amdgcn_sched_barrier(0);
    const LAS unsigned char* rb = img + row_base(lane); const LAS unsigned char* tb = img + tr_base(lane);
    f32x16 p0, p1;
#pragma unroll
    for (int i = 0; i < 16; ++i) { p0[i] = 0.f; p1[i] = 0.f; }
#pragma unroll
    for (int s = 0; s < 10; ++s) {
        const bf16x8 a0 = *(const LAS bf16x8*)(rb + KSTEP_B * s), a1 = *(const LAS bf16x8*)(rb + SUB_BYTES + KSTEP_B * s);
        p0 = ATT_MFMA(a0, qf[s], p0); p1 = ATT_MFMA(a1, qf[s], p1);
    }
    float mx = fmaxf(p0[0], p1[0]);
#pragma unroll
    for (int i = 1; i < 16; ++i) mx = fmaxf(mx, fmaxf(p0[i], p1[i]));
    mx = xhalf_max(mx);
    if (!__all(mx - mrun <= DEFER_THR)) {
        const float mn = fmaxf(mrun, mx), corr = __builtin_amdgcn_exp2f(mrun - mn); mrun = mn; lrun *= corr;
#pragma unroll
        for (int d = 0; d < 4; ++d)
#pragma unroll
            for (int i = 0; i < 16; ++i) o[d][i] *= corr;
    }
    float ls = 0.f;
#pragma unroll
    for (int i = 0; i < 16; ++i) { p0[i] = __builtin_amdgcn_exp2f(p0[i] - mrun); ls += p0[i]; }
    const bf16x8 pa = pack8(p0, 0), pb = pack8(p0, 1);
#pragma unroll
    for (int d = 0; d < 4; ++d) {
        { const s16x4 lo = vtr(tb + 2 * KSTEP_B * d), hi = vtr(tb + 2 * KSTEP_B * d + 128); o[d] = ATT_MFMA(__builtin_shufflevector(lo, hi, 0, 1, 2, 3, 4, 5, 6, 7), pa, o[d]); }
        { const s16x4 lo = vtr(tb + 2 * KSTEP_B * d + 512), hi = vtr(tb + 2 * KSTEP_B * d + 512 + 128); o[d] = ATT_MFMA(__builtin_shufflevector(lo, hi, 0, 1, 2, 3, 4, 5, 6, 7), pb, o[d]); }
    }
#pragma unroll
    for (int i = 0; i < 16; ++i) { p1[i] = __builtin_amdgcn_exp2f(p1[i] - mrun); ls += p1[i]; }
    lrun += ls;
    const bf16x8 pc = pack8(p1, 0), pd = pack8(p1, 1);
#pragma unroll
    for (int d = 0; d < 4; ++d) {
        { const s16x4 lo = vtr(tb + SUB_BYTES + 2 * KSTEP_B * d), hi = vtr(tb + SUB_BYTES + 2 * KSTEP_B * d + 128); o[d] = ATT_MFMA(__builtin_shufflevector(lo, hi, 0, 1, 2, 3, 4, 5, 6, 7), pc, o[d]); }
        { const s16x4 lo = vtr(tb + SUB_BYTES + 2 * KSTEP_B * d + 512), hi = vtr(tb + SUB_BYTES + 2 * KSTEP_B * d + 512 + 128); o[d] = ATT_MFMA(__builtin_shufflevector(lo, hi, 0, 1, 2, 3, 4, 5, 6, 7), pd, o[d]); }
    }
}

DI void prompt_unit(LAS unsigned char* lds, const bf16* QB, const bf16* CKVB, const bf16* KRB, bf16* OM, int b, int qblk, int tid, int wave, int lane) {
    const int r = lane & 31, h = lane >> 5;
    const int row0 = b * SEQ + qblk * 32, kb = b * SEQ;
    bf16x8 qf[10];
    { const bf16* qp = QB + (size_t)(row0 + r) * 1280 + wave * 160 + 8 * h;
#pragma unroll
      for (int s = 0; s < 10; ++s) qf[s] = *(const GAS bf16x8*)(qp + 16 * s); }
    f32x16 o[4];
#pragma unroll
    for (int d = 0; d < 4; ++d)
#pragma unroll
        for (int i = 0; i < 16; ++i) o[d][i] = 0.f;
    float mrun = -1e30f, lrun = 0.f;
    const int nsub = qblk + 1, ntile = (nsub + 1) >> 1;
    const int lrow0 = tid >> 4, lch = tid & 15, lrow1 = lrow0 + 32;
    const unsigned ld0 = (unsigned)(lrow0 >> 5) * SUB_BYTES + img_off(lrow0 & 31, lch), ld1 = (unsigned)(lrow1 >> 5) * SUB_BYTES + img_off(lrow1 & 31, lch);
    const int rrow = tid >> 2, rc = tid & 3; const unsigned rd = (unsigned)(rrow >> 5) * SUB_BYTES + img_off(rrow & 31, 16 + rc);
    const bf16* g0 = CKVB + (size_t)(kb + lrow0) * KVR + lch * 8; const bf16* g1 = CKVB + (size_t)(kb + lrow1) * KVR + lch * 8; const bf16* g2 = KRB + (size_t)(kb + rrow) * RD + rc * 8;
    v4u s0 = *(const GAS v4u*)g0, s1 = *(const GAS v4u*)g1, s2 = (tid < 256) ? *(const GAS v4u*)g2 : (v4u){0u, 0u, 0u, 0u};
    *(LAS v4u*)(lds + ld0) = s0; *(LAS v4u*)(lds + ld1) = s1; if (tid < 256) *(LAS v4u*)(lds + rd) = s2;
    __syncthreads();
    const int nfull = qblk >> 1;
#define PU_LOAD(tn) do { const size_t adv = (size_t)(tn) * 64; s0 = *(const GAS v4u*)(g0 + adv * KVR); s1 = *(const GAS v4u*)(g1 + adv * KVR); if (tid < 256) s2 = *(const GAS v4u*)(g2 + adv * RD); } while (0)
#define PU_WRITE(par) do { LAS unsigned char* nb = lds + (par) * (2 * SUB_BYTES); *(LAS v4u*)(nb + ld0) = s0; *(LAS v4u*)(nb + ld1) = s1; if (tid < 256) *(LAS v4u*)(nb + rd) = s2; } while (0)
    for (int t = 0; t < nfull; ++t) {
        PU_LOAD(t + 1);
        const LAS unsigned char* img = lds + (t & 1) * (2 * SUB_BYTES);
        tile64(img, qf, mrun, lrun, o, lane);
        PU_WRITE((t + 1) & 1); __syncthreads();
    }
    { const LAS unsigned char* img = lds + (nfull & 1) * (2 * SUB_BYTES);
      if (qblk & 1) { subtile<false>(img, qf, mrun, lrun, o, lane, 0); img += SUB_BYTES; }
      subtile<true>(img, qf, mrun, lrun, o, lane, r);
      __syncthreads(); }
#undef PU_LOAD
#undef PU_WRITE
    const float inv = 1.f / xhalf_sum(lrun);
    bf16* op = OM + (size_t)(row0 + r) * 1536 + wave * 128 + 4 * h;
#pragma unroll
    for (int d = 0; d < 4; ++d)
#pragma unroll
        for (int g = 0; g < 4; ++g)
            *(GAS v2u*)(op + 32 * d + 8 * g) = (v2u){pk2(o[d][4 * g] * inv, o[d][4 * g + 1] * inv), pk2(o[d][4 * g + 2] * inv, o[d][4 * g + 3] * inv)};
}

DI void sample_unit(LAS unsigned char* lds, const bf16* QB, const bf16* CKVB, const bf16* KRB, const float* cckv, const float* ckr, const int* ptab, float* PO, float* PML,
                    int b, int sp, int tid, int wave, int lane) {
    const int r = lane & 31, h = lane >> 5, qt = wave & 1, ks = wave >> 1;
    const int qr = 32 * qt + r, tq = qr >> 3, hd = qr & 7;
    bf16x8 qf[10];
    { const bf16* qp = QB + (size_t)(MP + b * DS + tq) * 1280 + hd * 160 + 8 * h;
#pragma unroll
      for (int s = 0; s < 10; ++s) qf[s] = *(const GAS bf16x8*)(qp + 16 * s); }
    f32x16 o[4];
#pragma unroll
    for (int d = 0; d < 4; ++d)
#pragma unroll
        for (int i = 0; i < 16; ++i) o[d][i] = 0.f;
    float mrun = -1e30f, lrun = 0.f;
    constexpr int PBUF = 4 * SUB_BYTES;
    unsigned ldl[4];
#pragma unroll
    for (int i = 0; i < 4; ++i) { const int row = (tid >> 4) + 32 * i; ldl[i] = (unsigned)(row >> 5) * SUB_BYTES + img_off(row & 31, tid & 15); }
    const int rrow = tid >> 2; const unsigned ldr = (unsigned)(rrow >> 5) * SUB_BYTES + img_off(rrow & 31, 16 + (tid & 3));
    const int* pt = ptab + b * NPAGE + sp * 64;
    f32x4 sl[8], sr[2];
    { const int pg = pt[0]; const float* pl = cckv + (size_t)pg * (PAGE * KVR) + (size_t)(tid >> 4) * KVR + (tid & 15) * 8; const float* prp = ckr + (size_t)pg * (PAGE * RD) + (size_t)rrow * RD + (tid & 3) * 4;
#pragma unroll
      for (int i = 0; i < 4; ++i) { sl[2 * i] = *(const GAS f32x4*)(pl + (size_t)i * 32 * KVR); sl[2 * i + 1] = *(const GAS f32x4*)(pl + (size_t)i * 32 * KVR + 4); }
      sr[0] = *(const GAS f32x4*)prp; sr[1] = *(const GAS f32x4*)(prp + 16); }
#define SAMP_WRITE(buf) do { _Pragma("unroll") for (int i = 0; i < 4; ++i) *(LAS v4u*)((buf) + ldl[i]) = (v4u){cvtpk(sl[2*i].x, sl[2*i].y), cvtpk(sl[2*i].z, sl[2*i].w), cvtpk(sl[2*i+1].x, sl[2*i+1].y), cvtpk(sl[2*i+1].z, sl[2*i+1].w)}; \
        *(LAS v4u*)((buf) + ldr) = (v4u){cvtpk(sr[0].x, sr[1].x), cvtpk(sr[0].y, sr[1].y), cvtpk(sr[0].z, sr[1].z), cvtpk(sr[0].w, sr[1].w)}; } while (0)
    SAMP_WRITE(lds);
    __syncthreads();
    for (int p = 0; p < 64; ++p) {
        const bool more = p + 1 < 64;
        if (more) { const int pg = pt[p + 1]; const float* pl = cckv + (size_t)pg * (PAGE * KVR) + (size_t)(tid >> 4) * KVR + (tid & 15) * 8; const float* prp = ckr + (size_t)pg * (PAGE * RD) + (size_t)rrow * RD + (tid & 3) * 4;
#pragma unroll
            for (int i = 0; i < 4; ++i) { sl[2 * i] = *(const GAS f32x4*)(pl + (size_t)i * 32 * KVR); sl[2 * i + 1] = *(const GAS f32x4*)(pl + (size_t)i * 32 * KVR + 4); }
            sr[0] = *(const GAS f32x4*)prp; sr[1] = *(const GAS f32x4*)(prp + 16); }
        subtile<false>(lds + (p & 1) * PBUF + ks * SUB_BYTES, qf, mrun, lrun, o, lane, 0);
        if (more) { LAS unsigned char* nb = lds + ((p + 1) & 1) * PBUF; SAMP_WRITE(nb); }
        __syncthreads();
    }
#undef SAMP_WRITE
    if (sp == 0) {
        LAS unsigned char* nb = lds;
        { const int row = tid >> 4, ch = tid & 15; v4u v = {0u, 0u, 0u, 0u}; if (row < DS) v = *(const GAS v4u*)(CKVB + (size_t)(MP + b * DS + row) * KVR + ch * 8); *(LAS v4u*)(nb + img_off(row, ch)) = v; }
        if (tid < 128) { const int row = tid >> 2, c = tid & 3; v4u v = {0u, 0u, 0u, 0u}; if (row < DS) v = *(const GAS v4u*)(KRB + (size_t)(MP + b * DS + row) * RD + c * 8); *(LAS v4u*)(nb + img_off(row, 16 + c)) = v; }
        __syncthreads();
        if (ks == 0) subtile<true>(nb, qf, mrun, lrun, o, lane, tq);
        __syncthreads();
    }
    const float lt = xhalf_sum(lrun);
    const int idx = b * 8 + sp * 4 + ks;
    if (h == 0) ((GAS f32x2*)PML)[(size_t)idx * 64 + qr] = (f32x2){mrun, lt};
    float* op = PO + ((size_t)idx * 64 + qr) * 128 + 4 * h;
#pragma unroll
    for (int d = 0; d < 4; ++d)
#pragma unroll
        for (int g = 0; g < 4; ++g) *(GAS f32x4*)(op + 32 * d + 8 * g) = (f32x4){o[d][4 * g], o[d][4 * g + 1], o[d][4 * g + 2], o[d][4 * g + 3]};
}
}

DI float rowsum16(float v) {
    v += __builtin_bit_cast(float, __builtin_amdgcn_update_dpp(0, __builtin_bit_cast(int, v), 0x128, 0xf, 0xf, false));
    v += __builtin_bit_cast(float, __builtin_amdgcn_update_dpp(0, __builtin_bit_cast(int, v), 0x124, 0xf, 0xf, false));
    v += __builtin_bit_cast(float, __builtin_amdgcn_update_dpp(0, __builtin_bit_cast(int, v), 0x122, 0xf, 0xf, false));
    v += __builtin_bit_cast(float, __builtin_amdgcn_update_dpp(0, __builtin_bit_cast(int, v), 0x121, 0xf, 0xf, false));
    return v;
}
constexpr int SCAN_STRIDE = 340, SCAN_CHUNK = 16, SCAN_PIECES = 85, SCAN_NBUF = 5, SCAN_AHEAD = 3;
constexpr int SCAN_BUF = 1536 * 16, SCAN_YOFF = SCAN_NBUF * SCAN_BUF, SCAN_YBUF = SCAN_CHUNK * 16 * 4;
static_assert(SCAN_YOFF + 2 * SCAN_YBUF <= RING_BYTES && SCAN_CHUNK * SCAN_PIECES <= 1536, "scan LDS map");
DI float dot4(const f32x4& x, const f32x4& y) { return fmaf(x.y, y.y, x.x * y.x) + fmaf(x.w, y.w, x.z * y.z); }
template <int VAR> DI void scan_item(LAS unsigned char* lds, const float* SC5, const float* RKV, const float* SCAL, float* Y, const float* init, float* fin, int m0, int T, int hd, int quarter, int tid, int wave, int lane) {
    constexpr size_t ASZ = (size_t)M * RWD;
    const int j = lane & 15, rowl = (wave & 3) * 4 + (lane >> 4), row = quarter * 16 + rowl;
    const bool isA = wave < 4;
    const int nchunk = (T + SCAN_CHUNK - 1) / SCAN_CHUNK, nst0 = min(SCAN_CHUNK, T);
    const char* sp[3]; unsigned sstr[3];
#pragma unroll
    for (int i = 0; i < 3; ++i) { int q = tid + 512 * i; if (q >= nst0 * SCAN_PIECES) q = 0;
        const int st = q / SCAN_PIECES, pc = q - st * SCAN_PIECES; const size_t mm = (size_t)(m0 + st); const float* src;
        if (pc < 80) { src = SC5 + (size_t)(pc >> 4) * ASZ + mm * RWD + hd * 64 + (pc & 15) * 4; sstr[i] = SCAN_CHUNK * RWD * 4; }
        else if (pc < 84) { src = RKV + mm * 1536 + 1024 + hd * 64 + quarter * 16 + (pc - 80) * 4; sstr[i] = SCAN_CHUNK * 1536 * 4; }
        else { src = SCAL + (mm * 8 + hd) * 4; sstr[i] = SCAN_CHUNK * 32 * 4; }
        sp[i] = (const char*)src; }
#define SCAN_DMA(c) do { const int cn_ = min((c), nchunk - 1); LAS unsigned char* db_ = lds + ((c) % SCAN_NBUF) * SCAN_BUF + wave * 1024; _Pragma("unroll") for (int i = 0; i < 3; ++i) \
        __builtin_amdgcn_global_load_lds((const GAS unsigned*)(sp[i] + (size_t)cn_ * sstr[i]), (LAS unsigned*)(db_ + i * 8192), 16, 0, 0); } while (0)
#define SCAN_WAIT_BAR() do { asm volatile("s_waitcnt vmcnt(3) lgkmcnt(0)" ::: "memory"); __builtin_amdgcn_s_barrier(); asm volatile("" ::: "memory"); } while (0)
    SCAN_DMA(0); SCAN_DMA(1); SCAN_DMA(2);
    asm volatile("s_waitcnt vmcnt(3) lgkmcnt(0)" ::: "memory"); __builtin_amdgcn_s_barrier(); asm volatile("" ::: "memory");
    f32x4 s = (f32x4){0.f, 0.f, 0.f, 0.f}, t, bq; float sa = 0.f, P1 = 0.f, P2 = 0.f, ypv = 0.f, br16 = 0.f;
    f32x4 cw, ck, cwr, cb4, ca; float cvv = 0.f; f32x2 csc;
#define SCAN_OP(g, off) (*(const LAS f32x4*)(lds + (((g) >> 4) % SCAN_NBUF) * SCAN_BUF + ((g) & 15) * (SCAN_STRIDE * 4) + (off) * 4 + 16 * j))
    if (isA) {
        if (init) s = *(const GAS f32x4*)(init + (size_t)row * 64 + 4 * j);
        const f32x4 a0 = SCAN_OP(0, 0), wr0 = SCAN_OP(0, 64), w0 = SCAN_OP(0, 128), b0 = SCAN_OP(0, 192), k0 = SCAN_OP(0, 256), a1 = SCAN_OP(1, 0);
        const LAS float* m0p = (const LAS float*)lds; const float vv0 = m0p[320 + rowl]; const f32x2 sc0 = *(const LAS f32x2*)(m0p + 336);
        sa = rowsum16(dot4(s, a0));
        t = s * w0 + k0 * vv0; bq = b0;
        P2 = dot4(t, a1); P1 = dot4(b0, a1);
        ypv = fmaf(vv0, sc0.y, dot4(s, wr0)); br16 = sc0.x;
        cw = SCAN_OP(1, 128); ck = SCAN_OP(1, 256); cwr = SCAN_OP(1, 64); cb4 = SCAN_OP(1, 192); ca = SCAN_OP(2, 0);
        { const LAS float* p1 = (const LAS float*)(lds + SCAN_STRIDE * 4); cvv = p1[320 + rowl]; csc = *(const LAS f32x2*)(p1 + 336); }
    }
    for (int c = 0; c < nchunk; ++c) {
        SCAN_DMA(c + SCAN_AHEAD);
        if (!isA && c >= 1) {
            const int cc = c - 1, t_ = tid - 256, st = t_ >> 4, r16 = t_ & 15;
            if (st < min(SCAN_CHUNK, T - cc * SCAN_CHUNK))
                Y[(size_t)(m0 + cc * SCAN_CHUNK + st) * RWD + hd * 64 + quarter * 16 + r16] = *(const LAS float*)(lds + SCAN_YOFF + (cc & 1) * SCAN_YBUF + (st * 16 + r16) * 4);
        }
        if (isA) {
            const int nst = min(SCAN_CHUNK, T - c * SCAN_CHUNK);
            const LAS unsigned char* b0p = lds + (c % SCAN_NBUF) * SCAN_BUF + 16 * j; const LAS unsigned char* b1p = lds + ((c + 1) % SCAN_NBUF) * SCAN_BUF + 16 * j;
            LAS float* yb = (LAS float*)(lds + SCAN_YOFF + (c & 1) * SCAN_YBUF) + rowl;
#pragma unroll
            for (int st = 0; st < SCAN_CHUNK; ++st) {
                if (st >= nst) break;
                const LAS unsigned char* q2 = (st + 2 < SCAN_CHUNK ? b0p + (st + 2) * (SCAN_STRIDE * 4) : b1p + (st + 2 - SCAN_CHUNK) * (SCAN_STRIDE * 4));
                const LAS unsigned char* q3 = (st + 3 < SCAN_CHUNK ? b0p + (st + 3) * (SCAN_STRIDE * 4) : b1p + (st + 3 - SCAN_CHUNK) * (SCAN_STRIDE * 4));
                const f32x4 nw = *(const LAS f32x4*)(q2 + 512), nk = *(const LAS f32x4*)(q2 + 1024), nwr = *(const LAS f32x4*)(q2 + 256), nb4 = *(const LAS f32x4*)(q2 + 768), na = *(const LAS f32x4*)(q3);
                const float nvv = *(const LAS float*)(q2 - 16 * j + (320 + rowl) * 4); const f32x2 nsc = *(const LAS f32x2*)(q2 - 16 * j + 336 * 4);
                float part = fmaf(sa, P1, P2);
                float yp = fmaf(sa, br16, ypv);
                s = bq * sa + t;
                if (VAR == 3) { part *= 0.99f; yp *= 0.99f; } else if (VAR == 2) { part = rowsum16(part); yp *= 0.99f; } else { part = rowsum16(part); yp = rowsum16(yp); }
                yb[st * 16] = yp;
                t = s * cw + ck * cvv; bq = cb4;
                P2 = dot4(t, ca); P1 = dot4(cb4, ca);
                ypv = fmaf(cvv, csc.y, dot4(s, cwr)); br16 = csc.x;
                sa = part;
                cw = nw; ck = nk; cwr = nwr; cb4 = nb4; ca = na; cvv = nvv; csc = nsc;
            }
        }
        if (isA || c == 0) asm volatile("s_waitcnt vmcnt(3) lgkmcnt(0)" ::: "memory"); else if (c == 1) asm volatile("s_waitcnt vmcnt(4) lgkmcnt(0)" ::: "memory"); else asm volatile("s_waitcnt vmcnt(5) lgkmcnt(0)" ::: "memory");
        __builtin_amdgcn_s_barrier(); asm volatile("" ::: "memory");
    }
    if (!isA) { const int cc = nchunk - 1, t_ = tid - 256, st = t_ >> 4, r16 = t_ & 15;
        if (st < min(SCAN_CHUNK, T - cc * SCAN_CHUNK))
            Y[(size_t)(m0 + cc * SCAN_CHUNK + st) * RWD + hd * 64 + quarter * 16 + r16] = *(const LAS float*)(lds + SCAN_YOFF + (cc & 1) * SCAN_YBUF + (st * 16 + r16) * 4); }
#undef SCAN_DMA
#undef SCAN_WAIT_BAR
#undef SCAN_OP
    if (isA) *(GAS f32x4*)(fin + (size_t)row * 64 + 4 * j) = s;
    asm volatile("s_waitcnt vmcnt(0) lgkmcnt(0)" ::: "memory"); __builtin_amdgcn_s_barrier(); asm volatile("" ::: "memory");
}

constexpr int Q_PSCAN = 32, Q_SATT = 256, Q_PATT = 1024, Q_SSCAN = 4096, Q_TOTAL = Q_PSCAN + Q_SATT + Q_PATT + Q_SSCAN;
template <int MODE, int VAR> DI void mixer_phase(const Ptrs& P, LAS unsigned char* lds, volatile LAS unsigned* MISC, gu32* ctl, int tid, int wave, int lane) {
    unsigned char* ws = P.ws;
    const bf16* QB = (const bf16*)(ws + WS_QB); const bf16* CKVB = (const bf16*)(ws + WS_CKVB); const bf16* KRB = (const bf16*)(ws + WS_KRB); bf16* OM = (bf16*)(ws + WS_OM);
    const float* SC5 = (const float*)(ws + WS_SC5); const float* RKV = (const float*)(ws + WS_RKV); const float* SCAL = (const float*)(ws + WS_SCAL); float* Y = (float*)(ws + WS_Y);
#define Q_POP() do { if (tid == 0) MISC[0] = __hip_atomic_fetch_add(ctl + CW_QHEAD, 1u, RLX_AGENT); __syncthreads(); it = (int)MISC[0]; __syncthreads(); it = __builtin_amdgcn_readfirstlane(it); } while (0)
    int it; Q_POP();
#ifndef MK_SKIP_PSCAN
    if (MODE == 0 || MODE == 1)
    while (it < Q_PSCAN) {
        if (VAR == 0) cs::cscan_item(lds, ws + WS_OPS, (const float*)(ws + WS_G15), RKV, Y, P.out + O_WKVP, it, tid, wave, lane);
        else cs::cscan_item(lds, ws + WS_OPS, (const float*)(ws + WS_G15), RKV, (float*)(ws + WS_END), (float*)(ws + WS_END + 80 * MiB), it, tid, wave, lane);
        Q_POP(); }
#endif
    if (MODE == 2 || MODE == 3) { while (it < Q_PSCAN) Q_POP(); }
    if (MODE == 3) { while (it < Q_PSCAN + Q_SATT) Q_POP(); }
#ifndef MK_SKIP_SATT
    if (MODE == 0 || MODE == 2)
    while (it < Q_PSCAN + Q_SATT) {
        const int u = it - Q_PSCAN; att::sample_unit(lds, QB, CKVB, KRB, P.in[2], P.in[3], (const int*)P.in[6], (float*)(ws + WS_PO), (float*)(ws + WS_PML), u >> 1, u & 1, tid, wave, lane);
        Q_POP(); }
#endif
#ifndef MK_SKIP_PATT
    if (MODE == 0 || MODE == 3)
    while (it < Q_PSCAN + Q_SATT + Q_PATT) {
        const int u = it - Q_PSCAN - Q_SATT; att::prompt_unit(lds, QB, CKVB, KRB, OM, u & 3, 255 - (u >> 2), tid, wave, lane);
        Q_POP(); }
#endif
#ifndef MK_SKIP_SSCAN
    if (MODE == 0)
    while (it < Q_TOTAL) {
        const int u = it - Q_PSCAN - Q_SATT - Q_PATT, ch = u >> 2, qtr = u & 3, b = ch >> 3, hd = ch & 7;
        scan_item<0>(lds, SC5, RKV, SCAL, Y, P.in[4] + (size_t)ch * 4096, P.out + O_WKVS + (size_t)ch * 4096, MP + b * DS, DS, hd, qtr, tid, wave, lane);
        Q_POP(); }
#endif
#undef Q_POP
}
constexpr int N_PHASES = 15;
#ifndef MK_REP_MIX
#define MK_REP_MIX 1
#endif
#ifndef MK_DUP_VAR
#define MK_DUP_VAR 0
#endif
#ifndef MK_DUP_MODE
#define MK_DUP_MODE 0
#endif
#ifndef MK_REP_EW
#define MK_REP_EW 1
#endif
#ifndef MK_REP_GEMM
#define MK_REP_GEMM 1
#endif
#define DUP_1(...)
#define DUP_2(...) xcd_barrier(bar); __VA_ARGS__
#define DUP_CAT(a, b) a##b
#define DUP_SEL(n) DUP_CAT(DUP_, n)

__global__ void __launch_bounds__(NWAVES * 64, 2) mk_fwd(Args args) {
    extern __shared__ __attribute__((aligned(16))) unsigned char lds_raw[];
    LAS unsigned char* lds = (LAS unsigned char*)lds_raw;
    volatile LAS unsigned* MISC = (volatile LAS unsigned*)(lds + MISC_OFF);
    const int tid = threadIdx.x, lane = tid & 63, wave = __builtin_amdgcn_readfirstlane(tid >> 6);
    const int G = gridDim.x, bx = blockIdx.x;
    const int gw = bx * NWAVES + wave, NGW = G * NWAVES;
    unsigned char* ws = args.ws;
#define P (*args_here())
    gu32* ctl = (gu32*)(ws + WS_CTL);
    for (int u = tid; u < (LDS_BYTES - LDSCTL_OFF) / 4; u += NWAVES * 64) ((LAS unsigned*)(lds + LDSCTL_OFF))[u] = 0u;
    __syncthreads();
    const int lo = args.ph_lo, hi = args.ph_hi;
    const bool one_launch = (hi - lo) > 1;
    XcdBarrier bar; bar.bar = (unsigned*)(ctl + CW_BAR); bar.x = 0; bar.st = nullptr;
    if (one_launch) bar = xcd_barrier_post((unsigned*)(ctl + CW_BAR), MISC + 8);
#ifndef MK_ONLY
#define MK_ONLY -1
#endif
#define IN(k) ((MK_ONLY < 0 || (k) == MK_ONLY) && lo <= (k) && (k) < hi)
#define SEAM(k) do { if (IN(k) && IN((k) + 1)) xcd_barrier(bar); } while (0)
    bf16* XNB = (bf16*)(ws + WS_XNB); bf16* HB = (bf16*)(ws + WS_HB); float* Z = (float*)(ws + WS_Z); float* X1 = (float*)(ws + WS_X1); float* X2 = (float*)(ws + WS_X2);
    const float* cosT = (const float*)(ws + WS_ROPE); const float* sinT = cosT + ROPE_N * 16;

    if (IN(0)) { p0_prologue(P, lds, gw, NGW, wave, lane); SEAM(0); }
#define PH1_BODY do {    \
        pg8::Gemm g{XNB, (const bf16*)(ws + WS_WGUA), M, 2 * FF, DM}; pg8::StaticOrder S; S.init(M, 2 * FF, G, bx); \
        pg8::EpiSwiGLU E{HB, FF}; \
        pg8::gemm_phase<pg8::EpiSwiGLU, pg8::StaticOrder, true, true>(lds + RING_OFF, g, S, E); } while (0)
    if (IN(1)) { PH1_BODY; DUP_SEL(MK_REP_GEMM)(PH1_BODY;) SEAM(1); }
#define SPLIT_BODY(Aop, Wop, KFULL) do { int k256 = 256; asm volatile("" : "+s"(k256)); \
        pg8::Gemm g{Aop, Wop, M, DM, k256, KFULL}; pg8::SplitOrder S; S.init(MS / 256, DM / 256, (KFULL) / 256, MP / 256, G, bx); \
        pg8::EpiPart E{(float*)(ws + WS_PART), DM, MP, (size_t)MS * DM}; \
        pg8::gemm_phase<pg8::EpiPart, pg8::SplitOrder, true, true>(lds + RING_OFF, g, S, E); } while (0)
#define PH2_BODY do {    \
        { pg8::Gemm g{HB, (const bf16*)(ws + WS_WDA), MP, DM, FF, 0}; pg8::StaticOrder S; S.init(MP, DM, G, bx); \
          pg8::EpiResid E{P.in[0], P.in[0], MP, Z, DM, ALPHA, 0.5f}; \
          pg8::gemm_phase<pg8::EpiResid, pg8::StaticOrder, true, true>(lds + RING_OFF, g, S, E); } \
        SPLIT_BODY(HB, (const bf16*)(ws + WS_WDA), FF); } while (0)
    if (IN(2)) { PH2_BODY; DUP_SEL(MK_REP_GEMM)(PH2_BODY;) SEAM(2); }
#define PH3_BODY do { ln_phase(Z, P.in[7], P.in[8], X1, XNB, (const float*)(ws + WS_PART), FF / 256, P.in[1], ALPHA, 0.5f, gw, NGW, lane); } while (0)
    if (IN(3)) { PH3_BODY; DUP_SEL(MK_REP_EW)(PH3_BODY;) SEAM(3); }
#define PH4_BODY do {    \
        pg8::Gemm g{XNB, (const bf16*)(ws + WS_WIN), M, INP, DM}; pg8::StaticOrder S; S.init(M, INP, G, bx); \
        pg8::EpiF32 E{(float*)(ws + WS_PROJ), INP}; \
        pg8::gemm_phase<pg8::EpiF32, pg8::StaticOrder, true, true>(lds + RING_OFF, g, S, E); } while (0)
    if (IN(4)) { PH4_BODY; DUP_SEL(MK_REP_GEMM)(PH4_BODY;) SEAM(4); }
#define PH5_BODY do { prep_a(P, gw, NGW, lane); } while (0)
    if (IN(5)) { PH5_BODY; DUP_SEL(MK_REP_EW)(PH5_BODY;) SEAM(5); }
#define PH6_BODY do {    \
        int k256 = 256; asm volatile("" : "+s"(k256));           \
        { pg8::Gemm g{(const bf16*)(ws + WS_CQN), (const bf16*)(ws + WS_WQ), M, 1280, k256}; pg8::StaticOrder S; S.init(M, 1280, G, bx); \
          pg8::EpiQ E{(bf16*)(ws + WS_QB), cosT, sinT, QSCALE}; \
          pg8::gemm_phase<pg8::EpiQ, pg8::StaticOrder, true, true>(lds + RING_OFF, g, S, E); } \
        { pg8::Gemm g{(const bf16*)(ws + WS_LA), (const bf16*)(ws + WS_WL), M, 1536, k256}; pg8::StaticOrder S; S.init(M, 1536, G, bx); \
          pg8::EpiF32 E{(float*)(ws + WS_LO), 1536}; \
          pg8::gemm_phase<pg8::EpiF32, pg8::StaticOrder, true, true>(lds + RING_OFF, g, S, E); } \
        } while (0)
    if (IN(6)) { PH6_BODY; DUP_SEL(MK_REP_GEMM)(PH6_BODY;) SEAM(6); }
#define PH7_BODY do { prep_c(P, gw, NGW, lane); xcd_barrier(bar); cs::chunk_prep((const float*)(ws + WS_SC5), (const float*)(ws + WS_RKV), ws + WS_OPS, (float*)(ws + WS_G15), lds, gw, NGW, wave, lane); } while (0)
    if (IN(7)) { PH7_BODY; DUP_SEL(MK_REP_EW)(PH7_BODY;) SEAM(7); }
    if (IN(8)) { mixer_phase<0, 0>(P, lds, MISC, ctl, tid, wave, lane); DUP_SEL(MK_REP_MIX)(mixer_phase<MK_DUP_MODE, MK_DUP_VAR>(P, lds, MISC, ctl + 64, tid, wave, lane);) SEAM(8); }
#define PH9_BODY do { post_phase(P, gw, NGW, lane); } while (0)
    if (IN(9)) { PH9_BODY; DUP_SEL(MK_REP_EW)(PH9_BODY;) SEAM(9); }
#define PH10_BODY do {   \
        { pg8::Gemm g{(const bf16*)(ws + WS_OM), (const bf16*)(ws + WS_WO), MP, DM, 1536, 0}; pg8::StaticOrder S; S.init(MP, DM, G, bx); \
          pg8::EpiResid E{X1, X1, M, Z, DM, ALPHA, 1.0f}; \
          pg8::gemm_phase<pg8::EpiResid, pg8::StaticOrder, true, true>(lds + RING_OFF, g, S, E); } \
        SPLIT_BODY((const bf16*)(ws + WS_OM), (const bf16*)(ws + WS_WO), 1536); } while (0)
    if (IN(10)) { PH10_BODY; DUP_SEL(MK_REP_GEMM)(PH10_BODY;) SEAM(10); }
#define PH11_BODY do { ln_phase(Z, P.in[30], P.in[31], X2, XNB, (const float*)(ws + WS_PART), 1536 / 256, X1 + (size_t)MP * DM, ALPHA, 1.0f, gw, NGW, lane); } while (0)
    if (IN(11)) { PH11_BODY; DUP_SEL(MK_REP_EW)(PH11_BODY;) SEAM(11); }
#define PH12_BODY do {   \
        pg8::Gemm g{XNB, (const bf16*)(ws + WS_WGUB), M, 2 * FF, DM}; pg8::StaticOrder S; S.init(M, 2 * FF, G, bx); \
        pg8::EpiSwiGLU E{HB, FF}; \
        pg8::gemm_phase<pg8::EpiSwiGLU, pg8::StaticOrder, true, true>(lds + RING_OFF, g, S, E); } while (0)
    if (IN(12)) { PH12_BODY; DUP_SEL(MK_REP_GEMM)(PH12_BODY;) SEAM(12); }
#define PH13_BODY do {   \
        { pg8::Gemm g{HB, (const bf16*)(ws + WS_WDB), MP, DM, FF, 0}; pg8::StaticOrder S; S.init(MP, DM, G, bx); \
          pg8::EpiResid E{X2, X2, M, Z, DM, ALPHA, 0.5f}; \
          pg8::gemm_phase<pg8::EpiResid, pg8::StaticOrder, true, true>(lds + RING_OFF, g, S, E); } \
        SPLIT_BODY(HB, (const bf16*)(ws + WS_WDB), FF); } while (0)
    if (IN(13)) { PH13_BODY; DUP_SEL(MK_REP_GEMM)(PH13_BODY;) SEAM(13); }
#define PH14_BODY do { ln_phase(Z, P.in[35], P.in[36], P.out + O_YP, nullptr, (const float*)(ws + WS_PART), FF / 256, X2 + (size_t)MP * DM, ALPHA, 0.5f, gw, NGW, lane); } while (0)
    if (IN(14)) { PH14_BODY; DUP_SEL(MK_REP_EW)(PH14_BODY;) }
#undef IN
#undef SEAM
#undef P
}

#ifndef MK_PER_PHASE
#define MK_PER_PHASE 0
#endif
extern "C" void kernel_launch(void* const* d_in, const int* in_sizes, int n_in, void* d_out, int out_size, void* d_ws, size_t ws_size, hipStream_t stream) {
    static int grid = 0;
    if (grid == 0) {
        if (n_in != 37 || (size_t)out_size != O_END || ws_size < WS_END) { fprintf(stderr, "kernel_launch: unexpected shapes: n_in %d out %d ws %zu\n", n_in, out_size, ws_size); grid = -1; return; }
        int dev = 0, cus = 0, per_cu = 0;
        if (hipGetDevice(&dev) != hipSuccess || hipDeviceGetAttribute(&cus, hipDeviceAttributeMultiprocessorCount, dev) != hipSuccess) { grid = -1; return; }
        if (hipFuncSetAttribute((const void*)mk_fwd, hipFuncAttributeMaxDynamicSharedMemorySize, LDS_BYTES) != hipSuccess) { fprintf(stderr, "kernel_launch: hipFuncSetAttribute failed\n"); grid = -1; return; }
        if (hipOccupancyMaxActiveBlocksPerMultiprocessor(&per_cu, (const void*)mk_fwd, NWAVES * 64, LDS_BYTES) != hipSuccess || per_cu < 1) { fprintf(stderr, "kernel_launch: occupancy query says %d\n", per_cu); }
        (void)hipGetLastError();
        grid = cus;
    }
    if (grid < 0) return;
    if (hipMemsetAsync((char*)d_ws + WS_CTL, 0, CTL_ZERO_BYTES, stream) != hipSuccess) return;
    Args a{};
    for (int i = 0; i < 37; ++i) a.in[i] = (const float*)d_in[i];
    a.out = (float*)d_out; a.ws = (unsigned char*)d_ws;
#if MK_PER_PHASE
    for (int p = 0; p < N_PHASES; ++p) { a.ph_lo = p; a.ph_hi = p + 1; hipLaunchKernelGGL(mk_fwd, dim3(grid), dim3(NWAVES * 64), LDS_BYTES, stream, a); }
#else
    a.ph_lo = 0; a.ph_hi = N_PHASES;
    hipLaunchKernelGGL(mk_fwd, dim3(grid), dim3(NWAVES * 64), LDS_BYTES, stream, a);
#endif
    const hipError_t le = hipPeekAtLastError();
    if (le != hipSuccess) fprintf(stderr, "kernel_launch: launch failed: %s\n", hipGetErrorName(le));
}
```

Baseline: 3.306 ms.

## Fuse prompt RWKV token-shift and decay prep into chunk_prep, drop SC5/RKV intermediates

For the prompt group, the token-shifted r/k/v rows and the per-channel decay, a, b and k' terms are no longer materialised in the RKV and SC5 workspaces. chunk_prep and the scan now recompute them from the projection buffer and LoRA outputs, using wave-wide DPP reductions for the k-norm and bonus terms. The gate is read directly from LO, and the v token-shift is applied inside the scan and post phase. This removes large fp32 intermediate writes and reads and one grid barrier, at the cost of redundant transcendental math and strided projection reads. A debug DUP_PH duplicate-phase hook is also added, off by default.

```diff
diff --git a/kernel.hip b/kernel.hip
--- a/kernel.hip
+++ b/kernel.hip
@@ -530,10 +530,11 @@
           float* sh = samp ? P.out + O_SHS + (size_t)bb * RWC : P.out + O_SHP + (size_t)bb * RWC;
 #pragma unroll
           for (int i = 0; i < 7; ++i) {
+              if (i < 6 && !samp && !last) continue;
               const f32x4 r = rw4[lane + 64 * i]; const f32x4 pv = pv4 ? pv4[lane + 64 * i] : (f32x4){0.f, 0.f, 0.f, 0.f};
               const f32x4 x = r + (pv - r) * mu4[i];
               if (last) ((GAS f32x4*)sh)[lane + 64 * i] = r;
-              if (i < 6) ((GAS f32x4*)(RKV + (size_t)m * 1536))[lane + 64 * i] = x;
+              if (i < 6) { if (samp) ((GAS f32x4*)(RKV + (size_t)m * 1536))[lane + 64 * i] = x; }
               else { f32x4 y;
                   if (lane < 16) { for (int j = 0; j < 4; ++j) { const float e = __expf(2.f * x[j]); y[j] = 1.f - 2.f / (e + 1.f); } }
                   else if (lane < 32) y = x;
@@ -553,7 +554,7 @@
     float w0v[8], a0v[8], kkv[8], kav[8], rkv[8];
 #pragma unroll
     for (int j = 0; j < 8; ++j) { w0v[j] = P.in[19][c0 + j]; a0v[j] = P.in[21][c0 + j]; kkv[j] = P.in[24][c0 + j]; kav[j] = P.in[25][c0 + j]; rkv[j] = P.in[26][c0 + j]; }
-    for (int m = gw; m < M; m += NGW) {
+    for (int m = MP + gw; m < M; m += NGW) {
         const float* rk = RKV + (size_t)m * 1536 + c0; const float* lo = LO + (size_t)m * 1536 + c0;
         float r[8], k[8], wl[8], al[8], gl[8];
         { const f32x4 a = ((const GAS f32x4*)rk)[0], b = ((const GAS f32x4*)rk)[1]; r[0]=a.x; r[1]=a.y; r[2]=a.z; r[3]=a.w; r[4]=b.x; r[5]=b.y; r[6]=b.z; r[7]=b.w; }
@@ -582,8 +583,6 @@
         ((GAS f32x4*)o)[0] = (f32x4){dec[0], dec[1], dec[2], dec[3]}; ((GAS f32x4*)o)[1] = (f32x4){dec[4], dec[5], dec[6], dec[7]}; o += ASZ;
         ((GAS f32x4*)o)[0] = (f32x4){bs[0], bs[1], bs[2], bs[3]}; ((GAS f32x4*)o)[1] = (f32x4){bs[4], bs[5], bs[6], bs[7]}; o += ASZ;
         ((GAS f32x4*)o)[0] = (f32x4){kp[0], kp[1], kp[2], kp[3]}; ((GAS f32x4*)o)[1] = (f32x4){kp[4], kp[5], kp[6], kp[7]};
-        float* go = G + (size_t)m * RWD + c0;
-        ((GAS f32x4*)go)[0] = (f32x4){gl[0], gl[1], gl[2], gl[3]}; ((GAS f32x4*)go)[1] = (f32x4){gl[4], gl[5], gl[6], gl[7]};
         if ((lane & 7) == 0) ((GAS f32x4*)(SCAL + ((size_t)m * 8 + (lane >> 3)) * 4))[0] = (f32x4){br * 0.0625f, kr * 0.0625f, bon, 0.f};
     }
 }
@@ -602,15 +601,19 @@
               const f32x2 o = ((const GAS f32x2*)(PO + ((size_t)(b * 8 + s) * 64 + qr) * 128))[lane]; acc += o * w; }
           const float inv = 1.f / L; const int tq = qr >> 3, hd = qr & 7;
           ((GAS unsigned*)(OM + (size_t)(MP + b * 8 + tq) * 1536 + hd * 128))[lane] = pk2(acc.x * inv, acc.y * inv); } }
-    { const float* Y = (const float*)(ws + WS_Y); const float* RKV = (const float*)(ws + WS_RKV); const float* G = (const float*)(ws + WS_G); const float* SCAL = (const float*)(ws + WS_SCAL);
+    { const float* Y = (const float*)(ws + WS_Y); const float* RKV = (const float*)(ws + WS_RKV); const float* LO = (const float*)(ws + WS_LO); const float* SCAL = (const float*)(ws + WS_SCAL);
       const int c0 = lane * 8; float lg[8], lb[8];
 #pragma unroll
       for (int j = 0; j < 8; ++j) { lg[j] = P.in[27][c0 + j]; lb[j] = P.in[28][c0 + j]; }
+      const float* PROJ = (const float*)(ws + WS_PROJ); const f32x4 muv0 = ((const GAS f32x4*)(P.in[18] + 1024 + c0))[0], muv1 = ((const GAS f32x4*)(P.in[18] + 1024 + c0))[1];
       for (int m = gw; m < M; m += NGW) {
           float y[8], v[8], g[8];
           { const GAS f32x4* p = (const GAS f32x4*)(Y + (size_t)m * RWD + c0); const f32x4 a = p[0], b = p[1]; y[0]=a.x; y[1]=a.y; y[2]=a.z; y[3]=a.w; y[4]=b.x; y[5]=b.y; y[6]=b.z; y[7]=b.w; }
-          { const GAS f32x4* p = (const GAS f32x4*)(RKV + (size_t)m * 1536 + 1024 + c0); const f32x4 a = p[0], b = p[1]; v[0]=a.x; v[1]=a.y; v[2]=a.z; v[3]=a.w; v[4]=b.x; v[5]=b.y; v[6]=b.z; v[7]=b.w; }
-          { const GAS f32x4* p = (const GAS f32x4*)(G + (size_t)m * RWD + c0); const f32x4 a = p[0], b = p[1]; g[0]=a.x; g[1]=a.y; g[2]=a.z; g[3]=a.w; g[4]=b.x; g[5]=b.y; g[6]=b.z; g[7]=b.w; }
+          if (m >= MP) { const GAS f32x4* p = (const GAS f32x4*)(RKV + (size_t)m * 1536 + 1024 + c0); const f32x4 a = p[0], b = p[1]; v[0]=a.x; v[1]=a.y; v[2]=a.z; v[3]=a.w; v[4]=b.x; v[5]=b.y; v[6]=b.z; v[7]=b.w; }
+          else { const GAS f32x4* p = (const GAS f32x4*)(PROJ + (size_t)m * INP + (INC - RWC) + 1024 + c0); f32x4 a = p[0], b = p[1];
+              f32x4 pa = {0.f, 0.f, 0.f, 0.f}, pb = pa; if ((m & (SEQ - 1)) != 0) { const GAS f32x4* pp = (const GAS f32x4*)(PROJ + (size_t)(m - 1) * INP + (INC - RWC) + 1024 + c0); pa = pp[0]; pb = pp[1]; }
+              a = a + (pa - a) * muv0; b = b + (pb - b) * muv1; v[0]=a.x; v[1]=a.y; v[2]=a.z; v[3]=a.w; v[4]=b.x; v[5]=b.y; v[6]=b.z; v[7]=b.w; }
+          { const GAS f32x4* p = (const GAS f32x4*)(LO + (size_t)m * 1536 + 1024 + c0); const f32x4 a = p[0], b = p[1]; g[0]=a.x; g[1]=a.y; g[2]=a.z; g[3]=a.w; g[4]=b.x; g[5]=b.y; g[6]=b.z; g[7]=b.w; }
           const float bon = SCAL[((size_t)m * 8 + (lane >> 3)) * 4 + 2];
           float s = 0.f;
 #pragma unroll
@@ -629,26 +632,51 @@
 typedef float f4 __attribute__((ext_vector_type(4)));
 DI unsigned cvtpk(float lo, float hi) { typedef float f2 __attribute__((ext_vector_type(2))); typedef __bf16 b2 __attribute__((ext_vector_type(2))); f2 v = {lo, hi}; b2 b = __builtin_convertvector(v, b2); return __builtin_bit_cast(unsigned, b); }
 DI unsigned short cvt1(float x) { return (unsigned short)(cvtpk(x, 0.f) & 0xffffu); }
+DI float wsum64(float v) {
+    { auto rr = __builtin_amdgcn_permlane32_swap(__float_as_uint(v), __float_as_uint(v), false, false); v = __uint_as_float(rr[0]) + __uint_as_float(rr[1]); }
+    v += __builtin_bit_cast(float, __builtin_amdgcn_update_dpp(0, __builtin_bit_cast(int, v), 0x128, 0xf, 0xf, false));
+    v += __builtin_bit_cast(float, __builtin_amdgcn_update_dpp(0, __builtin_bit_cast(int, v), 0x124, 0xf, 0xf, false));
+    v += __builtin_bit_cast(float, __builtin_amdgcn_update_dpp(0, __builtin_bit_cast(int, v), 0x122, 0xf, 0xf, false));
+    v += __builtin_bit_cast(float, __builtin_amdgcn_update_dpp(0, __builtin_bit_cast(int, v), 0x121, 0xf, 0xf, false));
+    return __builtin_bit_cast(float, __builtin_amdgcn_readlane(__builtin_bit_cast(int, v), 0)) + __builtin_bit_cast(float, __builtin_amdgcn_readlane(__builtin_bit_cast(int, v), 16));
+}
 #define CS_MFMA(a, b, c) __builtin_amdgcn_mfma_f32_16x16x32_bf16((a), (b), (c), 0, 0, 0)
 #define CS_LWAIT() asm volatile("s_waitcnt lgkmcnt(0)" ::: "memory")
 constexpr int NCHUNK = SEQ / 16, NTASK = NB * 8 * NCHUNK;
 constexpr int OPS_TASK = 10 * 1024;
 constexpr int L_AT = 0, L_RT = 2048, L_BT = 4096, L_KT = 6144, L_BH = 8192, L_KH = 10240, L_AB = 12288, L_AK = 13312, L_RB = 14336, L_RK = 15360;
 
-DI void chunk_prep(const float* SC5, const float* RKV, unsigned char* OPS, float* G15, LAS unsigned char* lds, int gw, int NGW, int wave, int lane) {
-    constexpr size_t ASZ = (size_t)M * RWD;
+DI void chunk_prep(const float* PROJ, const float* mu, const float* LO, const float* pw0, const float* pa0, const float* pkk, const float* pka, const float* prk, float* SCAL, unsigned char* OPS, float* G15, LAS unsigned char* lds, int gw, int NGW, int wave, int lane) {
     LAS unsigned char* base = lds + wave * 16384;
     const int d = lane, x = lane & 15, q = lane >> 4;
     for (int task = gw; task < NTASK; task += NGW) {
         const int chain = task / NCHUNK, c = task - chain * NCHUNK, bb = chain >> 3, hd = chain & 7;
         const size_t m0 = (size_t)bb * SEQ + (size_t)c * 16;
         float a[16], b[16], k[16], r[16]; float g = 1.f;
-        {   float w[16];
-#pragma unroll
-            for (int t = 0; t < 16; ++t) { const size_t o = (m0 + t) * RWD + hd * 64 + d;
-                a[t] = ((const GAS float*)SC5)[o]; w[t] = ((const GAS float*)SC5)[2 * ASZ + o]; b[t] = ((const GAS float*)SC5)[3 * ASZ + o]; k[t] = ((const GAS float*)SC5)[4 * ASZ + o]; r[t] = ((const GAS float*)RKV)[(m0 + t) * 1536 + hd * 64 + d]; }
-#pragma unroll
-            for (int t = 0; t < 16; ++t) { const float gm1 = g; g *= w[t]; const float inv = 1.0f / g; a[t] *= gm1; r[t] *= g; b[t] *= inv; k[t] *= inv; }
+        {
+            const int ch = hd * 64 + d;
+            const float w0v = ((const GAS float*)pw0)[ch], a0v = ((const GAS float*)pa0)[ch], kkv = ((const GAS float*)pkk)[ch], kav = ((const GAS float*)pka)[ch], rkv = ((const GAS float*)prk)[ch];
+            const float mur = ((const GAS float*)mu)[ch], muk = ((const GAS float*)mu)[512 + ch];
+            float w[16], wl[16], al[16];
+            { const GAS float* pj = (const GAS float*)PROJ + m0 * INP + (INC - RWC) + ch;
+              float pr_ = 0.f, pk_ = 0.f; if (c != 0) { pr_ = *(pj - INP); pk_ = *(pj - INP + 512); }
+#pragma unroll
+              for (int t = 0; t < 16; ++t) { const float xr = pj[(size_t)t * INP], xk = pj[(size_t)t * INP + 512]; r[t] = xr + (pr_ - xr) * mur; k[t] = xk + (pk_ - xk) * muk; pr_ = xr; pk_ = xk; } }
+#pragma unroll
+            for (int t = 0; t < 16; ++t) { const size_t o = (m0 + t) * 1536 + ch; wl[t] = ((const GAS float*)LO)[o]; al[t] = ((const GAS float*)LO)[o + 512]; }
+#pragma unroll
+            for (int t = 0; t < 16; ++t) {
+                const float z = -(w0v + wl[t]); const float sp = fmaxf(z, 0.f) + __logf(1.f + __expf(-fabsf(z)));
+                w[t] = __expf(-__expf(-sp - 0.5f));
+                const float av = __builtin_amdgcn_rcpf(1.f + __expf(-(a0v + al[t])));
+                const float kx = k[t] * kkv; const float nn = wsum64(kx * kx); const float kn = kx * __builtin_amdgcn_rsqf(fmaxf(nn, 1e-24f));
+                const float kp = k[t] * (1.f + (av - 1.f) * kav);
+                const float bon = wsum64(r[t] * kp * rkv);
+                if (lane == 0) ((GAS float*)SCAL)[((m0 + t) * 8 + hd) * 4 + 2] = bon;
+                a[t] = -kn; b[t] = kn * av; k[t] = kp;
+            }
+#pragma unroll
+            for (int t = 0; t < 16; ++t) { const float gm1 = g; g *= w[t]; const float inv = __builtin_amdgcn_rcpf(g); a[t] *= gm1; r[t] *= g; b[t] *= inv; k[t] *= inv; }
         }
         ((GAS float*)G15)[(size_t)task * 64 + d] = g;
 #pragma unroll
@@ -704,7 +732,7 @@
 
 constexpr int CBUF = 16384, CNBUF = 5, C_YOFF = CNBUF * CBUF, C_YBUF = 16 * 64 * 4;
 static_assert(C_YOFF + 2 * C_YBUF <= RING_BYTES, "chunked scan LDS map");
-DI void cscan_item(LAS unsigned char* lds, const unsigned char* OPS, const float* G15, const float* RKV, float* Y, float* fin, int chain, int tid, int wave, int lane) {
+DI void cscan_item(LAS unsigned char* lds, const unsigned char* OPS, const float* G15, const float* PROJ, const float* mu, float* Y, float* fin, int chain, int tid, int wave, int lane) {
     const int bb = chain >> 3, hd = chain & 7, i = lane & 15, q = lane >> 4, rowbase = 16 * (wave & 3);
     const bool comp = wave < 4;
     const size_t m0 = (size_t)bb * SEQ, task0 = (size_t)chain * NCHUNK;
@@ -713,7 +741,8 @@
     for (int k2 = 0; k2 < 2; ++k2) { int slot = wave + 8 * k2; if (slot == 15) slot = 0;
         if (slot < 10) { sp[k2] = (const char*)(OPS + (task0 * 10 + slot) * 1024 + lane * 16); sstr[k2] = OPS_TASK; }
         else if (slot == 10) { sp[k2] = (const char*)(G15 + task0 * 64) + (lane & 15) * 16; sstr[k2] = 256; }
-        else { sp[k2] = (const char*)(RKV + (m0 + 4 * (slot - 11) + (lane >> 4)) * 1536 + 1024 + hd * 64) + (lane & 15) * 16; sstr[k2] = 16 * 1536 * 4; } }
+        else { sp[k2] = (const char*)(PROJ + (m0 + 4 * (slot - 11) + (lane >> 4)) * INP + (INC - RWC) + 1024 + hd * 64) + (lane & 15) * 16; sstr[k2] = 16 * INP * 4; } }
+    const float muv = ((const GAS float*)mu)[1024 + hd * 64 + rowbase + i];
 #define CS_DMA(c) do { const int cn_ = min((c), NCHUNK - 1); LAS unsigned char* db_ = lds + ((c) % CNBUF) * CBUF + wave * 1024; _Pragma("unroll") for (int k2 = 0; k2 < 2; ++k2) \
         __builtin_amdgcn_global_load_lds((const GAS unsigned*)(sp[k2] + (size_t)cn_ * sstr[k2]), (LAS unsigned*)(db_ + k2 * 8192), 16, 0, 0); } while (0)
 #define CS_FLUSH(cc) do { const int t_ = (tid - 256) >> 4, c4_ = (tid - 256) & 15; \
@@ -732,7 +761,10 @@
             { v4u w; w.x = cvtpk(sacc[0].x, sacc[0].y); w.y = cvtpk(sacc[0].z, sacc[0].w); w.z = cvtpk(sacc[1].x, sacc[1].y); w.w = cvtpk(sacc[1].z, sacc[1].w); sb0 = __builtin_bit_cast(bf16x8, w);
               w.x = cvtpk(sacc[2].x, sacc[2].y); w.y = cvtpk(sacc[2].z, sacc[2].w); w.z = cvtpk(sacc[3].x, sacc[3].y); w.w = cvtpk(sacc[3].z, sacc[3].w); sb1 = __builtin_bit_cast(bf16x8, w); }
             const LAS float* vp = (const LAS float*)(buf + 11 * 1024) + (4 * q) * 64 + rowbase + i;
-            const float v0 = vp[0], v1 = vp[64], v2 = vp[128], v3 = vp[192];
+            float vm1 = 0.f;
+            if (q != 0) vm1 = vp[-64]; else if (c != 0) vm1 = ((const LAS float*)(lds + ((c + CNBUF - 1) % CNBUF) * CBUF + 11 * 1024))[15 * 64 + rowbase + i];
+            const float x0 = vp[0], x1 = vp[64], x2 = vp[128], x3 = vp[192];
+            const float v0 = x0 + (vm1 - x0) * muv, v1 = x1 + (x0 - x1) * muv, v2 = x2 + (x1 - x2) * muv, v3 = x3 + (x2 - x3) * muv;
             const unsigned vlo = cvtpk(v0, v1), vhi = cvtpk(v2, v3);
             const bf16x8 uv0 = __builtin_bit_cast(bf16x8, (v4u){0u, 0u, vlo, vhi});
             f4 u = {0.f, 0.f, 0.f, 0.f};
@@ -1056,8 +1088,8 @@
 #ifndef MK_SKIP_PSCAN
     if (MODE == 0 || MODE == 1)
     while (it < Q_PSCAN) {
-        if (VAR == 0) cs::cscan_item(lds, ws + WS_OPS, (const float*)(ws + WS_G15), RKV, Y, P.out + O_WKVP, it, tid, wave, lane);
-        else cs::cscan_item(lds, ws + WS_OPS, (const float*)(ws + WS_G15), RKV, (float*)(ws + WS_END), (float*)(ws + WS_END + 80 * MiB), it, tid, wave, lane);
+        if (VAR == 0) cs::cscan_item(lds, ws + WS_OPS, (const float*)(ws + WS_G15), (const float*)(ws + WS_PROJ), P.in[18], Y, P.out + O_WKVP, it, tid, wave, lane);
+        else cs::cscan_item(lds, ws + WS_OPS, (const float*)(ws + WS_G15), (const float*)(ws + WS_PROJ), P.in[18], (float*)(ws + WS_END), (float*)(ws + WS_END + 80 * MiB), it, tid, wave, lane);
         Q_POP(); }
 #endif
     if (MODE == 2 || MODE == 3) { while (it < Q_PSCAN) Q_POP(); }
@@ -1087,6 +1119,10 @@
 #ifndef MK_REP_MIX
 #define MK_REP_MIX 1
 #endif
+#ifndef MK_DUP_PH
+#define MK_DUP_PH -1
+#endif
+#define DUP_PH(k, ...) do { if (MK_DUP_PH == (k)) { xcd_barrier(bar); __VA_ARGS__ } } while (0)
 #ifndef MK_DUP_VAR
 #define MK_DUP_VAR 0
 #endif
@@ -1133,7 +1169,7 @@
         pg8::Gemm g{XNB, (const bf16*)(ws + WS_WGUA), M, 2 * FF, DM}; pg8::StaticOrder S; S.init(M, 2 * FF, G, bx); \
         pg8::EpiSwiGLU E{HB, FF}; \
         pg8::gemm_phase<pg8::EpiSwiGLU, pg8::StaticOrder, true, true>(lds + RING_OFF, g, S, E); } while (0)
-    if (IN(1)) { PH1_BODY; DUP_SEL(MK_REP_GEMM)(PH1_BODY;) SEAM(1); }
+    if (IN(1)) { PH1_BODY; DUP_PH(1, PH1_BODY;); DUP_SEL(MK_REP_GEMM)(PH1_BODY;) SEAM(1); }
 #define SPLIT_BODY(Aop, Wop, KFULL) do { int k256 = 256; asm volatile("" : "+s"(k256)); \
         pg8::Gemm g{Aop, Wop, M, DM, k256, KFULL}; pg8::SplitOrder S; S.init(MS / 256, DM / 256, (KFULL) / 256, MP / 256, G, bx); \
         pg8::EpiPart E{(float*)(ws + WS_PART), DM, MP, (size_t)MS * DM}; \
@@ -1143,16 +1179,16 @@
           pg8::EpiResid E{P.in[0], P.in[0], MP, Z, DM, ALPHA, 0.5f}; \
           pg8::gemm_phase<pg8::EpiResid, pg8::StaticOrder, true, true>(lds + RING_OFF, g, S, E); } \
         SPLIT_BODY(HB, (const bf16*)(ws + WS_WDA), FF); } while (0)
-    if (IN(2)) { PH2_BODY; DUP_SEL(MK_REP_GEMM)(PH2_BODY;) SEAM(2); }
+    if (IN(2)) { PH2_BODY; DUP_PH(2, PH2_BODY;); DUP_SEL(MK_REP_GEMM)(PH2_BODY;) SEAM(2); }
 #define PH3_BODY do { ln_phase(Z, P.in[7], P.in[8], X1, XNB, (const float*)(ws + WS_PART), FF / 256, P.in[1], ALPHA, 0.5f, gw, NGW, lane); } while (0)
-    if (IN(3)) { PH3_BODY; DUP_SEL(MK_REP_EW)(PH3_BODY;) SEAM(3); }
+    if (IN(3)) { PH3_BODY; DUP_PH(3, PH3_BODY;); DUP_SEL(MK_REP_EW)(PH3_BODY;) SEAM(3); }
 #define PH4_BODY do {    \
         pg8::Gemm g{XNB, (const bf16*)(ws + WS_WIN), M, INP, DM}; pg8::StaticOrder S; S.init(M, INP, G, bx); \
         pg8::EpiF32 E{(float*)(ws + WS_PROJ), INP}; \
         pg8::gemm_phase<pg8::EpiF32, pg8::StaticOrder, true, true>(lds + RING_OFF, g, S, E); } while (0)
-    if (IN(4)) { PH4_BODY; DUP_SEL(MK_REP_GEMM)(PH4_BODY;) SEAM(4); }
+    if (IN(4)) { PH4_BODY; DUP_PH(4, PH4_BODY;); DUP_SEL(MK_REP_GEMM)(PH4_BODY;) SEAM(4); }
 #define PH5_BODY do { prep_a(P, gw, NGW, lane); } while (0)
-    if (IN(5)) { PH5_BODY; DUP_SEL(MK_REP_EW)(PH5_BODY;) SEAM(5); }
+    if (IN(5)) { PH5_BODY; DUP_PH(5, PH5_BODY;); DUP_SEL(MK_REP_EW)(PH5_BODY;) SEAM(5); }
 #define PH6_BODY do {    \
         int k256 = 256; asm volatile("" : "+s"(k256));           \
         { pg8::Gemm g{(const bf16*)(ws + WS_CQN), (const bf16*)(ws + WS_WQ), M, 1280, k256}; pg8::StaticOrder S; S.init(M, 1280, G, bx); \
@@ -1162,33 +1198,33 @@
           pg8::EpiF32 E{(float*)(ws + WS_LO), 1536}; \
           pg8::gemm_phase<pg8::EpiF32, pg8::StaticOrder, true, true>(lds + RING_OFF, g, S, E); } \
         } while (0)
-    if (IN(6)) { PH6_BODY; DUP_SEL(MK_REP_GEMM)(PH6_BODY;) SEAM(6); }
-#define PH7_BODY do { prep_c(P, gw, NGW, lane); xcd_barrier(bar); cs::chunk_prep((const float*)(ws + WS_SC5), (const float*)(ws + WS_RKV), ws + WS_OPS, (float*)(ws + WS_G15), lds, gw, NGW, wave, lane); } while (0)
-    if (IN(7)) { PH7_BODY; DUP_SEL(MK_REP_EW)(PH7_BODY;) SEAM(7); }
+    if (IN(6)) { PH6_BODY; DUP_PH(6, PH6_BODY;); DUP_SEL(MK_REP_GEMM)(PH6_BODY;) SEAM(6); }
+#define PH7_BODY do { prep_c(P, gw, NGW, lane); cs::chunk_prep((const float*)(ws + WS_PROJ), P.in[18], (const float*)(ws + WS_LO), P.in[19], P.in[21], P.in[24], P.in[25], P.in[26], (float*)(ws + WS_SCAL), ws + WS_OPS, (float*)(ws + WS_G15), lds, gw, NGW, wave, lane); } while (0)
+    if (IN(7)) { PH7_BODY; DUP_PH(7, PH7_BODY;); DUP_SEL(MK_REP_EW)(PH7_BODY;) SEAM(7); }
     if (IN(8)) { mixer_phase<0, 0>(P, lds, MISC, ctl, tid, wave, lane); DUP_SEL(MK_REP_MIX)(mixer_phase<MK_DUP_MODE, MK_DUP_VAR>(P, lds, MISC, ctl + 64, tid, wave, lane);) SEAM(8); }
 #define PH9_BODY do { post_phase(P, gw, NGW, lane); } while (0)
-    if (IN(9)) { PH9_BODY; DUP_SEL(MK_REP_EW)(PH9_BODY;) SEAM(9); }
+    if (IN(9)) { PH9_BODY; DUP_PH(9, PH9_BODY;); DUP_SEL(MK_REP_EW)(PH9_BODY;) SEAM(9); }
 #define PH10_BODY do {   \
         { pg8::Gemm g{(const bf16*)(ws + WS_OM), (const bf16*)(ws + WS_WO), MP, DM, 1536, 0}; pg8::StaticOrder S; S.init(MP, DM, G, bx); \
           pg8::EpiResid E{X1, X1, M, Z, DM, ALPHA, 1.0f}; \
           pg8::gemm_phase<pg8::EpiResid, pg8::StaticOrder, true, true>(lds + RING_OFF, g, S, E); } \
         SPLIT_BODY((const bf16*)(ws + WS_OM), (const bf16*)(ws + WS_WO), 1536); } while (0)
-    if (IN(10)) { PH10_BODY; DUP_SEL(MK_REP_GEMM)(PH10_BODY;) SEAM(10); }
+    if (IN(10)) { PH10_BODY; DUP_PH(10, PH10_BODY;); DUP_SEL(MK_REP_GEMM)(PH10_BODY;) SEAM(10); }
 #define PH11_BODY do { ln_phase(Z, P.in[30], P.in[31], X2, XNB, (const float*)(ws + WS_PART), 1536 / 256, X1 + (size_t)MP * DM, ALPHA, 1.0f, gw, NGW, lane); } while (0)
-    if (IN(11)) { PH11_BODY; DUP_SEL(MK_REP_EW)(PH11_BODY;) SEAM(11); }
+    if (IN(11)) { PH11_BODY; DUP_PH(11, PH11_BODY;); DUP_SEL(MK_REP_EW)(PH11_BODY;) SEAM(11); }
 #define PH12_BODY do {   \
         pg8::Gemm g{XNB, (const bf16*)(ws + WS_WGUB), M, 2 * FF, DM}; pg8::StaticOrder S; S.init(M, 2 * FF, G, bx); \
         pg8::EpiSwiGLU E{HB, FF}; \
         pg8::gemm_phase<pg8::EpiSwiGLU, pg8::StaticOrder, true, true>(lds + RING_OFF, g, S, E); } while (0)
-    if (IN(12)) { PH12_BODY; DUP_SEL(MK_REP_GEMM)(PH12_BODY;) SEAM(12); }
+    if (IN(12)) { PH12_BODY; DUP_PH(12, PH12_BODY;); DUP_SEL(MK_REP_GEMM)(PH12_BODY;) SEAM(12); }
 #define PH13_BODY do {   \
         { pg8::Gemm g{HB, (const bf16*)(ws + WS_WDB), MP, DM, FF, 0}; pg8::StaticOrder S; S.init(MP, DM, G, bx); \
           pg8::EpiResid E{X2, X2, M, Z, DM, ALPHA, 0.5f}; \
           pg8::gemm_phase<pg8::EpiResid, pg8::StaticOrder, true, true>(lds + RING_OFF, g, S, E); } \
         SPLIT_BODY(HB, (const bf16*)(ws + WS_WDB), FF); } while (0)
-    if (IN(13)) { PH13_BODY; DUP_SEL(MK_REP_GEMM)(PH13_BODY;) SEAM(13); }
+    if (IN(13)) { PH13_BODY; DUP_PH(13, PH13_BODY;); DUP_SEL(MK_REP_GEMM)(PH13_BODY;) SEAM(13); }
 #define PH14_BODY do { ln_phase(Z, P.in[35], P.in[36], P.out + O_YP, nullptr, (const float*)(ws + WS_PART), FF / 256, X2 + (size_t)MP * DM, ALPHA, 0.5f, gw, NGW, lane); } while (0)
-    if (IN(14)) { PH14_BODY; DUP_SEL(MK_REP_EW)(PH14_BODY;) }
+    if (IN(14)) { PH14_BODY; DUP_PH(14, PH14_BODY;); DUP_SEL(MK_REP_EW)(PH14_BODY;) }
 #undef IN
 #undef SEAM
 #undef P
```

Result: faster. 3.066 ms (-7.3%).
